# Kernel tuning notes

Hardware: AMD Instinct MI355X
Metric: run time of the kernel (lower is better)

The kernel has to match this reference:

```python
"""Hybrid bidirectional encoder trunk (DEPTH layers) applied to two request groups that share all weights.

Inputs:
  x_prompt   (BATCH, SEQ, D_MODEL)        x_sample   (DEC_BATCH, DEC_SEQ, D_MODEL)
  mem_prompt (BATCH, N_MEM, D_MODEL)      mem_sample (DEC_BATCH, N_MEM, D_MODEL)
  plus per-layer weights stacked along a leading layer axis.
Outputs: (y_prompt (BATCH, SEQ, D_MODEL), y_sample (DEC_BATCH, DEC_SEQ, D_MODEL)).

Layer l:  x += 1/2 SwiGLU1(rms x)
          x += Mixer_l(rms x)
          x += CrossAttn(rms x, rms mem)
          x += 1/2 SwiGLU2(rms x)
Even l: Mixer = [bidirectional S5 (64 groups x 16 ch, 64-dim complex state) | differential attention
        with ALiBi (8 heads)], one combined input projection, one output projection.
Odd l:  Mixer = grouped-query attention (16 q heads / 4 kv heads) with per-head RMS-normalised q, k and
        2-D axial rotary positions on a (ROWS, GRID_W) token grid.
A final RMSNorm ends the trunk.
"""
import math
import jax
import jax.numpy as jnp
from jax import lax

D_MODEL = 2048
BATCH = 1
SEQ = 8192
DEPTH = 4
DEC_BATCH = 1
DEC_SEQ = 16384

N_EVEN = (DEPTH + 1) // 2
N_ODD = DEPTH // 2
EPS = 1e-6
Q_BLOCK = 128
GRID_W = 64
N_MEM = 256
D_FF = 5632

S5_WIDTH = D_MODEL // 2
S5_GROUP = 16
S5_GROUPS = S5_WIDTH // S5_GROUP
S5_STATE = 64
S5_DT_MIN = 1e-3
S5_DT_MAX = 1e-1
S5_LAMBDA_RE_MAX = -1e-4

DIFF_WIDTH = D_MODEL - S5_WIDTH
DIFF_HEAD = 64
DIFF_HEADS = DIFF_WIDTH // (2 * DIFF_HEAD)
DIFF_VHEAD = 2 * DIFF_HEAD
DIFF_SUBLN_EPS = 1e-5
EVEN_IN = S5_WIDTH + 3 * DIFF_WIDTH

GQA_HEAD = 128
GQA_HEADS = D_MODEL // GQA_HEAD
GQA_KV_HEADS = 4
GQA_GROUP = GQA_HEADS // GQA_KV_HEADS
ODD_IN = (GQA_HEADS + 2 * GQA_KV_HEADS) * GQA_HEAD
ROPE_AXIS = GQA_HEAD // 2
ROPE_THETA = 10000.0

X_HEADS = 4
X_HEAD = D_MODEL // X_HEADS


def rmsnorm(x, g, eps=EPS):
    xf = x.astype(jnp.float32)
    y = xf * lax.rsqrt(jnp.mean(xf * xf, axis=-1, keepdims=True) + eps)
    return (y * g.astype(jnp.float32)).astype(x.dtype)


def swiglu(h, w_gu, w_down):
    g, u = jnp.split(h @ w_gu, 2, axis=-1)
    return (jax.nn.silu(g) * u) @ w_down


def alibi_slopes(n):
    return jnp.asarray([2.0 ** (-8.0 * (i + 1) / n) for i in range(n)], dtype=jnp.float32)


def s5_combine(e1, e2):
    a1r, a1i, b1r, b1i = e1
    a2r, a2i, b2r, b2i = e2
    ar = a2r * a1r - a2i * a1i
    ai = a2r * a1i + a2i * a1r
    br = a2r * b1r - a2i * b1i + b2r
    bi = a2r * b1i + a2i * b1r + b2i
    return (ar, ai, br, bi)


def s5_mixer(u, lam_re, lam_im, log_dt, b_re, b_im, c_re, c_im, d_skip, glu_w, glu_b):
    bsz, L, _ = u.shape
    uf = u.astype(jnp.float32).reshape(bsz, L, S5_GROUPS, S5_GROUP)
    y = d_skip.astype(jnp.float32).reshape(S5_GROUPS, S5_GROUP) * uf
    for direction in range(2):
        lr = jnp.minimum(lam_re[direction].astype(jnp.float32), S5_LAMBDA_RE_MAX)
        li = lam_im[direction].astype(jnp.float32)
        dt = jnp.exp(log_dt[direction].astype(jnp.float32))[:, None]
        mag = jnp.exp(lr * dt)
        ab_re = mag * jnp.cos(li * dt)
        ab_im = mag * jnp.sin(li * dt)
        nr = ab_re - 1.0
        den = lr * lr + li * li
        f_re = ((nr * lr + ab_im * li) / den)[..., None]
        f_im = ((ab_im * lr - nr * li) / den)[..., None]
        br = b_re[direction].astype(jnp.float32)
        bi = b_im[direction].astype(jnp.float32)
        bb_re = f_re * br - f_im * bi
        bb_im = f_re * bi + f_im * br
        bu_re = jnp.einsum('blgh,gph->blgp', uf, bb_re)
        bu_im = jnp.einsum('blgh,gph->blgp', uf, bb_im)
        a_re = jnp.broadcast_to(ab_re, bu_re.shape)
        a_im = jnp.broadcast_to(ab_im, bu_im.shape)
        _, _, x_re, x_im = lax.associative_scan(
            s5_combine, (a_re, a_im, bu_re, bu_im), reverse=(direction == 1), axis=1)
        cr = c_re[direction].astype(jnp.float32)
        ci = c_im[direction].astype(jnp.float32)
        y = y + jnp.einsum('blgp,ghp->blgh', x_re, cr) - jnp.einsum('blgp,ghp->blgh', x_im, ci)
    y = y.reshape(bsz, L, S5_WIDTH).astype(u.dtype)
    g = jax.nn.gelu(y)
    return g * jax.nn.sigmoid(g @ glu_w + glu_b)


def diff_attention(q, k, v, lam, lambda_init, subln_g):
    bsz, H, _, L, d = q.shape
    nb = L // Q_BLOCK
    slopes = alibi_slopes(H)
    kpos = jnp.arange(L, dtype=jnp.int32)
    scale = d ** -0.5
    qb = q.reshape(bsz, H, 2, nb, Q_BLOCK, d).transpose(3, 0, 1, 2, 4, 5)
    starts = jnp.arange(nb, dtype=jnp.int32) * Q_BLOCK

    def block(args):
        qi, s0 = args
        qpos = s0 + jnp.arange(Q_BLOCK, dtype=jnp.int32)
        dist = jnp.abs(qpos[:, None] - kpos[None, :]).astype(jnp.float32)
        bias = -slopes[:, None, None] * dist
        s = jnp.einsum('bhmqd,bhmkd->bhmqk', qi, k,
                       preferred_element_type=jnp.float32) * scale + bias[None, :, None]
        p = jax.nn.softmax(s, axis=-1)
        a = p[:, :, 0] - lam * p[:, :, 1]
        return jnp.einsum('bhqk,bhke->bhqe', a.astype(v.dtype), v)

    o = lax.map(block, (qb, starts))
    o = o.transpose(1, 2, 0, 3, 4).reshape(bsz, H, L, 2 * d)
    return rmsnorm(o, subln_g, eps=DIFF_SUBLN_EPS) * (1.0 - lambda_init)


def even_mixer(h, w_in, w_out, lam_re, lam_im, log_dt, b_re, b_im, c_re, c_im, d_skip,
               glu_w, glu_b, lq1, lk1, lq2, lk2, subln_g, layer_idx):
    bsz, L, _ = h.shape
    z = h @ w_in
    u, q, k, v = jnp.split(z, [S5_WIDTH, S5_WIDTH + DIFF_WIDTH, S5_WIDTH + 2 * DIFF_WIDTH], axis=-1)
    ya = s5_mixer(u, lam_re, lam_im, log_dt, b_re, b_im, c_re, c_im, d_skip, glu_w, glu_b)
    q = q.reshape(bsz, L, DIFF_HEADS, 2, DIFF_HEAD).transpose(0, 2, 3, 1, 4)
    k = k.reshape(bsz, L, DIFF_HEADS, 2, DIFF_HEAD).transpose(0, 2, 3, 1, 4)
    v = v.reshape(bsz, L, DIFF_HEADS, DIFF_VHEAD).transpose(0, 2, 1, 3)
    lambda_init = 0.8 - 0.6 * math.exp(-0.3 * layer_idx)
    lam = (jnp.exp(jnp.sum(lq1.astype(jnp.float32) * lk1.astype(jnp.float32)))
           - jnp.exp(jnp.sum(lq2.astype(jnp.float32) * lk2.astype(jnp.float32))) + lambda_init)
    yb = diff_attention(q, k, v, lam, lambda_init, subln_g)
    yb = yb.transpose(0, 2, 1, 3).reshape(bsz, L, DIFF_WIDTH)
    return jnp.concatenate([ya, yb.astype(ya.dtype)], axis=-1) @ w_out


def axial_rope_tables(L):
    rows = L // GRID_W
    r = jnp.repeat(jnp.arange(rows, dtype=jnp.float32), GRID_W)
    c = jnp.tile(jnp.arange(GRID_W, dtype=jnp.float32), rows)
    inv = ROPE_THETA ** (-jnp.arange(0, ROPE_AXIS, 2, dtype=jnp.float32) / ROPE_AXIS)
    ang = jnp.stack([r[:, None] * inv, c[:, None] * inv], axis=1)
    return jnp.cos(ang), jnp.sin(ang)


def apply_axial_rope(x, cos, sin):
    xs = x.astype(jnp.float32).reshape(x.shape[:-1] + (2, 2, ROPE_AXIS // 2))
    x1 = xs[..., 0, :]
    x2 = xs[..., 1, :]
    o1 = x1 * cos - x2 * sin
    o2 = x2 * cos + x1 * sin
    return jnp.stack([o1, o2], axis=-2).reshape(x.shape).astype(x.dtype)


def gqa_attention(q, k, v):
    bsz, hk, g, L, d = q.shape
    nb = L // Q_BLOCK
    scale = d ** -0.5
    qb = q.reshape(bsz, hk, g, nb, Q_BLOCK, d).transpose(3, 0, 1, 2, 4, 5)

    def block(qi):
        s = jnp.einsum('bhgqd,bhkd->bhgqk', qi, k, preferred_element_type=jnp.float32) * scale
        p = jax.nn.softmax(s, axis=-1)
        return jnp.einsum('bhgqk,bhkd->bhgqd', p.astype(v.dtype), v)

    o = lax.map(block, qb)
    return o.transpose(1, 2, 3, 0, 4, 5).reshape(bsz, hk, g, L, d)


def odd_mixer(h, w_in, w_out, q_g, k_g, cos, sin):
    bsz, L, _ = h.shape
    z = h @ w_in
    q, k, v = jnp.split(z, [GQA_HEADS * GQA_HEAD, (GQA_HEADS + GQA_KV_HEADS) * GQA_HEAD], axis=-1)
    q = rmsnorm(q.reshape(bsz, L, GQA_HEADS, GQA_HEAD), q_g).transpose(0, 2, 1, 3)
    k = rmsnorm(k.reshape(bsz, L, GQA_KV_HEADS, GQA_HEAD), k_g).transpose(0, 2, 1, 3)
    v = v.reshape(bsz, L, GQA_KV_HEADS, GQA_HEAD).transpose(0, 2, 1, 3)
    q = apply_axial_rope(q, cos, sin).reshape(bsz, GQA_KV_HEADS, GQA_GROUP, L, GQA_HEAD)
    k = apply_axial_rope(k, cos, sin)
    o = gqa_attention(q, k, v)
    o = o.transpose(0, 3, 1, 2, 4).reshape(bsz, L, D_MODEL)
    return o @ w_out


def cross_attention(h, m, w_q, w_kv, w_o):
    bsz, L, _ = h.shape
    n = m.shape[1]
    q = (h @ w_q).reshape(bsz, L, X_HEADS, X_HEAD)
    k, v = jnp.split(m @ w_kv, 2, axis=-1)
    k = k.reshape(bsz, n, X_HEADS, X_HEAD)
    v = v.reshape(bsz, n, X_HEADS, X_HEAD)
    s = jnp.einsum('blhd,bnhd->bhln', q, k, preferred_element_type=jnp.float32) * (X_HEAD ** -0.5)
    p = jax.nn.softmax(s, axis=-1)
    o = jnp.einsum('bhln,bnhd->blhd', p.astype(v.dtype), v).reshape(bsz, L, D_MODEL)
    return o @ w_o


def encoder(x, mem, p):
    L = x.shape[1]
    cos, sin = axial_rope_tables(L)
    for l in range(DEPTH):
        x = x + 0.5 * swiglu(rmsnorm(x, p['ffn1_norm'][l]), p['ffn1_w_gu'][l], p['ffn1_w_down'][l])
        h = rmsnorm(x, p['mix_norm'][l])
        if l % 2 == 0:
            e = l // 2
            x = x + even_mixer(h, p['even_w_in'][e], p['even_w_out'][e],
                               p['s5_lambda_re'][e], p['s5_lambda_im'][e], p['s5_log_dt'][e],
                               p['s5_b_re'][e], p['s5_b_im'][e], p['s5_c_re'][e], p['s5_c_im'][e],
                               p['s5_d'][e], p['s5_glu_w'][e], p['s5_glu_b'][e],
                               p['diff_lambda_q1'][e], p['diff_lambda_k1'][e],
                               p['diff_lambda_q2'][e], p['diff_lambda_k2'][e],
                               p['diff_subln'][e], l)
        else:
            o = l // 2
            x = x + odd_mixer(h, p['odd_w_in'][o], p['odd_w_out'][o],
                              p['gqa_q_norm'][o], p['gqa_k_norm'][o], cos, sin)
        x = x + cross_attention(rmsnorm(x, p['cross_norm'][l]), rmsnorm(mem, p['mem_norm'][l]),
                                p['cross_w_q'][l], p['cross_w_kv'][l], p['cross_w_o'][l])
        x = x + 0.5 * swiglu(rmsnorm(x, p['ffn2_norm'][l]), p['ffn2_w_gu'][l], p['ffn2_w_down'][l])
    return rmsnorm(x, p['final_norm'])


def _dense(k, shape, fan_in):
    return jax.random.normal(k, shape, jnp.float32) * (fan_in ** -0.5)


def _gain(k, shape):
    return 1.0 + 0.02 * jax.random.normal(k, shape, jnp.float32)


def setup_inputs(seed: int = 0) -> dict:
    key = jax.random.key(seed)
    ks = list(jax.random.split(key, 48))
    G, P, H = S5_GROUPS, S5_STATE, S5_GROUP
    n_idx = jnp.arange(P, dtype=jnp.float32)
    d = {}
    d['x_prompt'] = jax.random.normal(ks[0], (BATCH, SEQ, D_MODEL), jnp.float32)
    d['x_sample'] = jax.random.normal(ks[1], (DEC_BATCH, DEC_SEQ, D_MODEL), jnp.float32)
    d['mem_prompt'] = jax.random.normal(ks[2], (BATCH, N_MEM, D_MODEL), jnp.float32)
    d['mem_sample'] = jax.random.normal(ks[3], (DEC_BATCH, N_MEM, D_MODEL), jnp.float32)
    d['ffn1_norm'] = _gain(ks[4], (DEPTH, D_MODEL))
    d['ffn1_w_gu'] = _dense(ks[5], (DEPTH, D_MODEL, 2 * D_FF), D_MODEL)
    d['ffn1_w_down'] = _dense(ks[6], (DEPTH, D_FF, D_MODEL), D_FF)
    d['mix_norm'] = _gain(ks[7], (DEPTH, D_MODEL))
    d['even_w_in'] = _dense(ks[8], (N_EVEN, D_MODEL, EVEN_IN), D_MODEL)
    d['even_w_out'] = _dense(ks[9], (N_EVEN, D_MODEL, D_MODEL), D_MODEL)
    d['s5_lambda_re'] = -0.5 + 0.01 * jax.random.normal(ks[10], (N_EVEN, 2, G, P), jnp.float32)
    d['s5_lambda_im'] = math.pi * n_idx + 0.01 * jax.random.normal(ks[11], (N_EVEN, 2, G, P), jnp.float32)
    d['s5_log_dt'] = jax.random.uniform(ks[12], (N_EVEN, 2, G), jnp.float32,
                                        math.log(S5_DT_MIN), math.log(S5_DT_MAX))
    d['s5_b_re'] = _dense(ks[13], (N_EVEN, 2, G, P, H), 2 * H)
    d['s5_b_im'] = _dense(ks[14], (N_EVEN, 2, G, P, H), 2 * H)
    d['s5_c_re'] = _dense(ks[15], (N_EVEN, 2, G, H, P), 2 * P)
    d['s5_c_im'] = _dense(ks[16], (N_EVEN, 2, G, H, P), 2 * P)
    d['s5_d'] = jax.random.normal(ks[17], (N_EVEN, S5_WIDTH), jnp.float32)
    d['s5_glu_w'] = _dense(ks[18], (N_EVEN, S5_WIDTH, S5_WIDTH), S5_WIDTH)
    d['s5_glu_b'] = 0.01 * jax.random.normal(ks[19], (N_EVEN, S5_WIDTH), jnp.float32)
    d['diff_lambda_q1'] = 0.1 * jax.random.normal(ks[20], (N_EVEN, DIFF_HEAD), jnp.float32)
    d['diff_lambda_k1'] = 0.1 * jax.random.normal(ks[21], (N_EVEN, DIFF_HEAD), jnp.float32)
    d['diff_lambda_q2'] = 0.1 * jax.random.normal(ks[22], (N_EVEN, DIFF_HEAD), jnp.float32)
    d['diff_lambda_k2'] = 0.1 * jax.random.normal(ks[23], (N_EVEN, DIFF_HEAD), jnp.float32)
    d['diff_subln'] = _gain(ks[24], (N_EVEN, DIFF_VHEAD))
    d['odd_w_in'] = _dense(ks[25], (N_ODD, D_MODEL, ODD_IN), D_MODEL)
    d['odd_w_out'] = _dense(ks[26], (N_ODD, D_MODEL, D_MODEL), D_MODEL)
    d['gqa_q_norm'] = _gain(ks[27], (N_ODD, GQA_HEAD))
    d['gqa_k_norm'] = _gain(ks[28], (N_ODD, GQA_HEAD))
    d['cross_norm'] = _gain(ks[29], (DEPTH, D_MODEL))
    d['mem_norm'] = _gain(ks[30], (DEPTH, D_MODEL))
    d['cross_w_q'] = _dense(ks[31], (DEPTH, D_MODEL, D_MODEL), D_MODEL)
    d['cross_w_kv'] = _dense(ks[32], (DEPTH, D_MODEL, 2 * D_MODEL), D_MODEL)
    d['cross_w_o'] = _dense(ks[33], (DEPTH, D_MODEL, D_MODEL), D_MODEL)
    d['ffn2_norm'] = _gain(ks[34], (DEPTH, D_MODEL))
    d['ffn2_w_gu'] = _dense(ks[35], (DEPTH, D_MODEL, 2 * D_FF), D_MODEL)
    d['ffn2_w_down'] = _dense(ks[36], (DEPTH, D_FF, D_MODEL), D_FF)
    d['final_norm'] = _gain(ks[37], (D_MODEL,))
    return d


def reference(x_prompt, x_sample, mem_prompt, mem_sample,
              ffn1_norm, ffn1_w_gu, ffn1_w_down, mix_norm,
              even_w_in, even_w_out, s5_lambda_re, s5_lambda_im, s5_log_dt,
              s5_b_re, s5_b_im, s5_c_re, s5_c_im, s5_d, s5_glu_w, s5_glu_b,
              diff_lambda_q1, diff_lambda_k1, diff_lambda_q2, diff_lambda_k2, diff_subln,
              odd_w_in, odd_w_out, gqa_q_norm, gqa_k_norm,
              cross_norm, mem_norm, cross_w_q, cross_w_kv, cross_w_o,
              ffn2_norm, ffn2_w_gu, ffn2_w_down, final_norm):
    p = dict(ffn1_norm=ffn1_norm, ffn1_w_gu=ffn1_w_gu, ffn1_w_down=ffn1_w_down, mix_norm=mix_norm,
             even_w_in=even_w_in, even_w_out=even_w_out, s5_lambda_re=s5_lambda_re,
             s5_lambda_im=s5_lambda_im, s5_log_dt=s5_log_dt, s5_b_re=s5_b_re, s5_b_im=s5_b_im,
             s5_c_re=s5_c_re, s5_c_im=s5_c_im, s5_d=s5_d, s5_glu_w=s5_glu_w, s5_glu_b=s5_glu_b,
             diff_lambda_q1=diff_lambda_q1, diff_lambda_k1=diff_lambda_k1,
             diff_lambda_q2=diff_lambda_q2, diff_lambda_k2=diff_lambda_k2, diff_subln=diff_subln,
             odd_w_in=odd_w_in, odd_w_out=odd_w_out, gqa_q_norm=gqa_q_norm, gqa_k_norm=gqa_k_norm,
             cross_norm=cross_norm, mem_norm=mem_norm, cross_w_q=cross_w_q, cross_w_kv=cross_w_kv,
             cross_w_o=cross_w_o, ffn2_norm=ffn2_norm, ffn2_w_gu=ffn2_w_gu, ffn2_w_down=ffn2_w_down,
             final_norm=final_norm)
    y_prompt = encoder(x_prompt, mem_prompt, p)
    y_sample = encoder(x_sample, mem_sample, p)
    return (y_prompt, y_sample)
```

## Files before the change

### kernel.hip

```cpp
#include <hip/hip_runtime.h>
#include <cstdio>
#include <cstdint>

#define GAS __attribute__((address_space(1)))
#define LAS __attribute__((address_space(3)))
typedef unsigned short bf16_t;
typedef short bf16x8 __attribute__((ext_vector_type(8)));
typedef short s16x4 __attribute__((ext_vector_type(4)));
typedef float f32x2 __attribute__((ext_vector_type(2)));
typedef float f32x4 __attribute__((ext_vector_type(4)));
typedef float f32x8 __attribute__((ext_vector_type(8)));
typedef float f32x16 __attribute__((ext_vector_type(16)));
typedef unsigned u32x2 __attribute__((ext_vector_type(2)));
typedef unsigned u32x4 __attribute__((ext_vector_type(4)));
typedef GAS unsigned gu32;
#define RLX_AGENT __ATOMIC_RELAXED, __HIP_MEMORY_SCOPE_AGENT
#define LDS_WAIT() asm volatile("s_waitcnt lgkmcnt(0)" ::: "memory")
#define VM_WAIT() asm volatile("s_waitcnt vmcnt(0)" ::: "memory")
#define SBAR() __builtin_amdgcn_sched_barrier(0)

__device__ __forceinline__ unsigned cvt_pk_bf16(float lo, float hi) { unsigned r; asm volatile("v_cvt_pk_bf16_f32 %0, %1, %2" : "=v"(r) : "v"(lo), "v"(hi)); return r; }
__device__ __forceinline__ float bf2f(unsigned short b) { return __uint_as_float(((unsigned)b) << 16); }
__device__ __forceinline__ float bflo(unsigned w) { return __uint_as_float(w << 16); }
__device__ __forceinline__ float bfhi(unsigned w) { return __uint_as_float(w & 0xffff0000u); }
__device__ __forceinline__ unsigned short f2bf(float f) { unsigned u = __float_as_uint(f); return (unsigned short)((u + 0x7fffu + ((u >> 16) & 1u)) >> 16); }
__device__ __forceinline__ float fast_rcp(float x) { return __builtin_amdgcn_rcpf(x); }
__device__ __forceinline__ float fast_exp2(float x) { return __builtin_amdgcn_exp2f(x); }
__device__ __forceinline__ float sigmoidf_fast(float x) { return fast_rcp(1.0f + fast_exp2(-1.4426950408889634f * x)); }
__device__ __forceinline__ float silu_f(float x) { return x * sigmoidf_fast(x); }
__device__ __forceinline__ float gelu_tanh_f(float y) { const float z = y + 0.044715f * y * y * y; return y * fast_rcp(1.0f + fast_exp2(-2.3022081982f * z)); }
__device__ __forceinline__ float wave_sum(float v) {
#pragma unroll
    for (int o = 1; o < 64; o <<= 1) v += __shfl_xor(v, o);
    return v;
}

#define XB_TMO      128
#define XB_XCNT(j)  (256  + 64 * (j))
#define XB_XSUB(j)  (1280 + 64 * (j))
#define XB_XGEN(j)  (2304 + 64 * (j))
#define XB_TOP      3328
#define XB_TOPGEN   3392
#define XCD_BAR_WORDS 3456
#define XB_SPIN_CAP (1u << 22)

__device__ __forceinline__ unsigned xb_ld(unsigned* p)              { return __hip_atomic_load(p, __ATOMIC_RELAXED, __HIP_MEMORY_SCOPE_AGENT); }
__device__ __forceinline__ unsigned xb_add(unsigned* p, unsigned v) { return __hip_atomic_fetch_add(p, v, __ATOMIC_RELAXED, __HIP_MEMORY_SCOPE_AGENT); }
__device__ __forceinline__ unsigned xb_xcc_id() { return (unsigned)__builtin_amdgcn_s_getreg((3 << 11) | 20) & 0xFu; }
#define XB_SPIN(cond, bar) do { unsigned _sp = 0; while (cond) { __builtin_amdgcn_s_sleep(1); \
    if ((++_sp & 255u) == 0u) { if (xb_ld(&(bar)[XB_TMO])) break; if (_sp > XB_SPIN_CAP) { atomicAdd(&(bar)[XB_TMO], 1u); break; } } } } while (0)

struct XcdBarrier { unsigned* bar; unsigned x; volatile LAS unsigned* st; };

__device__ __forceinline__ XcdBarrier xcd_barrier_post(unsigned* bar, volatile LAS unsigned* st) {
    XcdBarrier b; b.bar = bar; b.x = xb_xcc_id(); b.st = st;
    if (threadIdx.x == 0) (void)xb_add(&bar[XB_XCNT(b.x)], 1u);
    return b;
}
__device__ __forceinline__ void xcd_barrier_complete(unsigned* bar, unsigned x, unsigned& nloc, unsigned& nx) {
    const unsigned G = gridDim.x * gridDim.y * gridDim.z;
    unsigned sum, cnt, mine, sp = 0u;
    for (;;) {
        sum = 0u; cnt = 0u; mine = 0u;
#pragma unroll
        for (unsigned j = 0; j < 16; ++j) { const unsigned c = xb_ld(&bar[XB_XCNT(j)]); sum += c; cnt += (c > 0u) ? 1u : 0u; mine = (j == x) ? c : mine; }
        if (sum == G) break;
        __builtin_amdgcn_s_sleep(1);
        if ((++sp & 255u) == 0u) { if (xb_ld(&bar[XB_TMO])) break; if (sp > XB_SPIN_CAP) { atomicAdd(&bar[XB_TMO], 1u); break; } }
    }
    nloc = mine > 0u ? mine : 1u; nx = cnt > 0u ? cnt : 1u;
}
__device__ __forceinline__ void xcd_barrier(const XcdBarrier& b) {
    asm volatile("s_waitcnt vmcnt(0)" ::: "memory");
    __syncthreads();
    if (threadIdx.x == 0) {
        unsigned* bar = b.bar;
        __builtin_amdgcn_s_waitcnt(0);
        unsigned nloc = b.st[0], nx = b.st[1];
        if (nloc == 0u) { xcd_barrier_complete(bar, b.x, nloc, nx); b.st[0] = nloc; b.st[1] = nx; }
        const unsigned old = xb_add(&bar[XB_XSUB(b.x)], 1u);
        const unsigned gen = old / nloc;
        if (old + 1u == (gen + 1u) * nloc) {
            __builtin_amdgcn_fence(__ATOMIC_RELEASE, "agent");
            asm volatile("s_waitcnt vmcnt(0)" ::: "memory");
            const unsigned og = xb_add(&bar[XB_TOP], 1u);
            const unsigned tg = og / nx;
            if (og + 1u == (tg + 1u) * nx) xb_add(&bar[XB_TOPGEN], 1u);
            else XB_SPIN(xb_ld(&bar[XB_TOPGEN]) == tg, bar);
            __builtin_amdgcn_fence(__ATOMIC_ACQUIRE, "agent");
            xb_add(&bar[XB_XGEN(b.x)], 1u);
            asm volatile("s_waitcnt vmcnt(0)" ::: "memory");
        } else {
            XB_SPIN(xb_ld(&bar[XB_XGEN(b.x)]) == gen, bar);
            __builtin_amdgcn_fence(__ATOMIC_ACQUIRE, "agent");
            asm volatile("s_waitcnt vmcnt(0)" ::: "memory");
        }
    }
    __syncthreads();
}

namespace pg8 {
constexpr int BM = 256, BK = 64, HALF = 128, HTB = HALF * BK * 2, STAGE_BYTES = 8 * HTB, NXCD = 8, WGM = 8;
__host__ __device__ __forceinline__ int lds_byte(int r, int c) { const int st = (r >> 4) * 2 + (c >> 5), rr = r & 15, cc = c & 31, ob = rr * 64 + cc * 2; return st * 1024 + (ob ^ (((ob >> 9) & 1) << 5)); }
__host__ __device__ __forceinline__ void stage_rc(int b, int& R, int& C) { const int st = b / 1024, sb = b % 1024, swz = sb ^ (((sb >> 9) & 1) << 5); R = (st >> 1) * 16 + swz / 64; C = (st & 1) * 32 + (swz % 64) / 2; }
__host__ __device__ __forceinline__ int perm32(int rho) { const int n = rho >> 4, i = rho & 15; return 8 * (i >> 2) + 4 * n + (i & 3); }

struct Unit { int pm, pn, z; };
struct Enum {
    int nM, nN, nZ, nwg, G, c;
    __device__ __forceinline__ void init(int nM_, int nN_, int nZ_, int G_, int c_) { nM = nM_; nN = nN_; nZ = nZ_; nwg = nM * nN * nZ; G = G_; c = c_; }
    __device__ __forceinline__ bool next(int i, Unit& u) const {
        const long L = (long)i * G + c; if (L >= nwg) return false;
        int wgid = (int)L; { const int q = nwg / NXCD, r = nwg % NXCD, xcd = wgid % NXCD, off = wgid / NXCD; wgid = (xcd < r ? xcd * (q + 1) : r * (q + 1) + (xcd - r) * q) + off; }
        const int per = nM * nN; u.z = wgid / per; wgid -= u.z * per;
        const int nig = WGM * nN, gid = wgid / nig, fm = gid * WGM, gsz = (nM - fm) < WGM ? (nM - fm) : WGM;
        u.pm = fm + ((wgid % nig) % gsz); u.pn = (wgid % nig) / gsz; return true;
    }
};

template <class Epi, class Sched>
__device__ __forceinline__ void gemm_phase(LAS unsigned char* lds, const int lda, const int ldb, const int K, const Sched& S, const Epi& E, const int tid) {
    const int wid = __builtin_amdgcn_readfirstlane(tid >> 6), lane = tid & 63, wr = wid >> 2, wc = wid & 3, fr = lane & 15, fq = lane >> 4;
    const int nt = K / BK;
    unsigned voffA[2], voffB[2];
#pragma unroll
    for (int i = 0; i < 2; ++i) { int R, C; stage_rc(tid * 16 + i * 8192, R, C); const int Rb = Epi::PERM ? ((R & ~31) + perm32(R & 31)) : R;
        voffA[i] = (unsigned)(R * lda + C) * 2u; voffB[i] = (unsigned)(Rb * ldb + C) * 2u; }
    const size_t kstep = (size_t)(BK * 2);
    const size_t hstepA = (size_t)HALF * lda * 2, hstepB = (size_t)HALF * ldb * 2;
    const unsigned ldsw = (unsigned)wid * 1024u;
    const int aoff = lds_byte(wr * 64 + fr, fq * 8), boff = lds_byte(wc * 32 + fr, fq * 8);
#define PG8_SA(b, h) (((b) * 2 + (h)) * HTB)
#define PG8_SB(b, h) ((4 + (b) * 2 + (h)) * HTB)
#define PG8_STAGE(bufoff, gbase, voff) do { _Pragma("unroll") for (int _i = 0; _i < 2; ++_i) \
        __builtin_amdgcn_global_load_lds((const unsigned*)((const char*)(gbase) + (voff)[_i]), (LAS unsigned*)(lds + (bufoff) + ldsw + _i * 8192), 16, 0, 0); } while (0)
#define PG8_LDA(dst, b, h) do { _Pragma("unroll") for (int m = 0; m < 4; ++m) _Pragma("unroll") for (int k = 0; k < 2; ++k) dst[m][k] = *(const LAS bf16x8*)(lds + PG8_SA(b, h) + aoff + m * 2048 + k * 1024); } while (0)
#define PG8_LDB(dst, b, h) do { _Pragma("unroll") for (int n = 0; n < 2; ++n) _Pragma("unroll") for (int k = 0; k < 2; ++k) dst[n][k] = *(const LAS bf16x8*)(lds + PG8_SB(b, h) + boff + n * 2048 + k * 1024); } while (0)
#define PG8_MMA(ai, bj, At, Bt) do { __builtin_amdgcn_s_setprio(1); _Pragma("unroll") for (int m = 0; m < 4; ++m) _Pragma("unroll") for (int n = 0; n < 2; ++n) _Pragma("unroll") for (int k = 0; k < 2; ++k) \
        acc[ai][bj][m][n] = __builtin_amdgcn_mfma_f32_16x16x32_bf16(Bt[n][k], At[m][k], acc[ai][bj][m][n], 0, 0, 0); __builtin_amdgcn_s_setprio(0); } while (0)
#define PG8_WAIT_V(n) asm volatile("s_waitcnt vmcnt(" #n ")" ::: "memory")
#define PG8_WAIT_L(n) asm volatile("s_waitcnt lgkmcnt(" #n ")" ::: "memory")
#define PG8_BAR __builtin_amdgcn_s_barrier()
#define PG8_SCHED __builtin_amdgcn_sched_barrier(0)
    Unit cur, nxt; int ui = 0;
    if (!S.next(0, cur)) return;
    f32x4 acc[2][2][4][2];
#pragma unroll
    for (int a = 0; a < 2; ++a)
#pragma unroll
        for (int b = 0; b < 2; ++b)
#pragma unroll
            for (int m = 0; m < 4; ++m)
#pragma unroll
                for (int n = 0; n < 2; ++n) acc[a][b][m][n] = (f32x4){0.f, 0.f, 0.f, 0.f};
    bf16x8 At[4][2], B0[2][2], B1[2][2];
    const char* cA = S.a_base(cur); const char* cB = S.b_base(cur);
    {
        PG8_STAGE(PG8_SB(0, 0), cB, voffB); PG8_STAGE(PG8_SB(0, 1), cB + hstepB, voffB); PG8_STAGE(PG8_SA(0, 0), cA, voffA); PG8_STAGE(PG8_SA(0, 1), cA + hstepA, voffA);
        if (wr == 1) PG8_BAR;
        PG8_WAIT_V(2); PG8_BAR;
        PG8_STAGE(PG8_SB(1, 0), cB + kstep, voffB); PG8_STAGE(PG8_SA(1, 0), cA + kstep, voffA); PG8_STAGE(PG8_SB(1, 1), cB + hstepB + kstep, voffB);
        PG8_WAIT_V(6); PG8_BAR;
    }
    for (;;) {
        if constexpr (Epi::PREFETCH) E.prefetch(lds, cur, ui, wid, lane);
        const bool has_next = S.next(ui + 1, nxt);
        const char* nA = has_next ? S.a_base(nxt) : cA; const char* nB = has_next ? S.b_base(nxt) : cB;
        for (int t = 0; t < nt; t += 2) {
            const bool last = (t == nt - 2);
            const char* a1 = cA + (size_t)(t + 1) * kstep;
            const char* a2 = last ? nA : cA + (size_t)(t + 2) * kstep; const char* b2 = last ? nB : cB + (size_t)(t + 2) * kstep;
            const char* a3 = a2 + kstep; const char* b3 = b2 + kstep;
            PG8_LDB(B0, 0, 0); PG8_LDB(B1, 0, 1); PG8_SCHED; PG8_LDA(At, 0, 0); PG8_STAGE(PG8_SA(1, 1), a1 + hstepA, voffA);
            PG8_WAIT_V(8); PG8_WAIT_L(0); PG8_BAR; PG8_MMA(0, 0, At, B0); PG8_MMA(0, 1, At, B1); PG8_BAR; PG8_SCHED;
            PG8_LDA(At, 0, 1); PG8_STAGE(PG8_SB(0, 0), b2, voffB); PG8_STAGE(PG8_SB(0, 1), b2 + hstepB, voffB); PG8_STAGE(PG8_SA(0, 0), a2, voffA);
            PG8_WAIT_V(8); PG8_WAIT_L(0); PG8_BAR; PG8_MMA(1, 0, At, B0); PG8_MMA(1, 1, At, B1); PG8_BAR; PG8_SCHED;
            PG8_LDB(B0, 1, 0); PG8_LDB(B1, 1, 1); PG8_SCHED; PG8_LDA(At, 1, 0); PG8_STAGE(PG8_SA(0, 1), a2 + hstepA, voffA);
            PG8_WAIT_V(8); PG8_WAIT_L(0); PG8_BAR; PG8_MMA(0, 0, At, B0); PG8_MMA(0, 1, At, B1); PG8_BAR; PG8_SCHED;
            PG8_LDA(At, 1, 1); PG8_STAGE(PG8_SB(1, 0), b3, voffB); PG8_STAGE(PG8_SB(1, 1), b3 + hstepB, voffB); PG8_STAGE(PG8_SA(1, 0), a3, voffA);
            PG8_WAIT_V(8); PG8_WAIT_L(0); PG8_BAR; PG8_MMA(1, 0, At, B0); PG8_MMA(1, 1, At, B1); PG8_BAR; PG8_SCHED;
        }
        if (wr == 0) PG8_BAR;
        E(acc, cur, wr, wc, fr, fq, ui);
        if (!has_next) break;
#pragma unroll
        for (int a = 0; a < 2; ++a)
#pragma unroll
            for (int b = 0; b < 2; ++b)
#pragma unroll
                for (int m = 0; m < 4; ++m)
#pragma unroll
                    for (int n = 0; n < 2; ++n) acc[a][b][m][n] = (f32x4){0.f, 0.f, 0.f, 0.f};
        cur = nxt; cA = nA; cB = nB; ++ui;
        if (wr == 1) PG8_BAR;
    }
    PG8_WAIT_V(0);
    PG8_BAR;
#undef PG8_SA
#undef PG8_SB
#undef PG8_STAGE
#undef PG8_LDA
#undef PG8_LDB
#undef PG8_MMA
#undef PG8_WAIT_V
#undef PG8_WAIT_L
#undef PG8_BAR
#undef PG8_SCHED
}
}

constexpr int DM = 2048, T_P = 8192, T_S = 16384, TT = T_P + T_S, DEPTH = 4, NMEM = 256, DFF = 5632;
constexpr int S5W = 1024, S5G = 64, S5H = 16, S5P = 64, LC = 32, NCH = TT / LC, NCH_P = T_P / LC;
constexpr int S5K1 = LC * S5H  , S5NS = 4 * S5P  , S5K2 = S5K1 + S5NS  ;
constexpr int EVEN_IN = 4096, ODD_IN = 3072, ZLD = 3072;
constexpr float EPS = 1e-6f, SUBLN_EPS = 1e-5f;
constexpr int NWAVES = 8, NTHREADS = 512;

enum { I_XP = 0, I_XS, I_MP, I_MS, I_F1N, I_F1GU, I_F1D, I_MIXN, I_EWIN, I_EWOUT, I_LRE, I_LIM, I_LDT, I_BRE, I_BIM, I_CRE, I_CIM, I_S5D, I_GLUW, I_GLUB,
       I_LQ1, I_LK1, I_LQ2, I_LK2, I_SUBLN, I_OWIN, I_OWOUT, I_QN, I_KN, I_CN, I_MN, I_CWQ, I_CWKV, I_CWO, I_F2N, I_F2GU, I_F2D, I_FINN, N_IN };

constexpr size_t MiB = 1u << 20;
constexpr size_t WS_CTL = 0, CTL_BYTES = 2 * MiB;
constexpr size_t WS_WGU = 2 * MiB;
constexpr size_t SZ_WGU = (size_t)2 * DFF * DM * 2;
constexpr size_t WS_WD = WS_WGU + 8 * SZ_WGU;
constexpr size_t SZ_WD = (size_t)DM * DFF * 2;
constexpr size_t WS_WINE = WS_WD + 8 * SZ_WD;
constexpr size_t SZ_WINE = (size_t)EVEN_IN * DM * 2;
constexpr size_t WS_WOUTE = WS_WINE + 2 * SZ_WINE;
constexpr size_t SZ_SQ = (size_t)DM * DM * 2;
constexpr size_t WS_GLU = WS_WOUTE + 2 * SZ_SQ;
constexpr size_t SZ_GLU = (size_t)S5W * S5W * 2;
constexpr size_t WS_WINO = WS_GLU + 2 * SZ_GLU;
constexpr size_t SZ_WINO = (size_t)ODD_IN * DM * 2;
constexpr size_t WS_WOUTO = WS_WINO + 2 * SZ_WINO;
constexpr size_t WS_KF = WS_WOUTO + 2 * SZ_SQ;
constexpr size_t SZ_KF = (size_t)1024 * DM * 2;
constexpr size_t WS_VWT = WS_KF + 8 * SZ_KF;
constexpr size_t WS_WST = WS_VWT + 8 * SZ_KF;
constexpr size_t SZ_WST = (size_t)S5NS * S5K1 * 2;
constexpr size_t WS_TG = WS_WST + 2 * 64 * SZ_WST;
constexpr size_t SZ_TG = (size_t)S5K1 * S5K2 * 2;
constexpr size_t WS_HB = WS_TG + 2 * 64 * SZ_TG;
constexpr size_t SZ_HB = (size_t)TT * DM * 2;
constexpr size_t WS_MISC = WS_HB + SZ_HB;
constexpr size_t MISC_ROPE = 0, MISC_AL = 65536  , MISC_LAM = 65536 + 131072  , MISC_PSS = 262144  ;
constexpr size_t WS_POOL = WS_MISC + MiB;
constexpr size_t PL_ACT = 0;
constexpr size_t PL_Z = 0;
constexpr size_t PL_UX = 144 * MiB;
constexpr size_t PL_SST = 216 * MiB;
constexpr size_t PL_GB = 264 * MiB;
constexpr size_t PL_CAT = 312 * MiB;
constexpr size_t PL_STASH = 408 * MiB;
constexpr size_t PL_CS = 0;
constexpr size_t PL_CP = 96 * MiB;
constexpr size_t PL_WQB = 0;
constexpr size_t PL_WKVT = 32 * MiB;
constexpr size_t PL_WOT = 96 * MiB;
constexpr size_t PL_MEMN = 128 * MiB;
constexpr size_t PL_KVB = 136 * MiB;
constexpr size_t POOL_BYTES = 440 * MiB;
constexpr size_t WS_END = WS_POOL + POOL_BYTES;

constexpr int CW_BAR = 4096;
constexpr int CW_DBG = 1024;
constexpr int CW_QKB = 2048;
constexpr int CW_QUEUE = 2304;

constexpr int EXCH_OFF = 131072  , PSSB_OFF = 139264  , RING_BYTES = 155648, MISC_OFF = RING_BYTES + 320, LDS_BYTES = 159744;

struct Args { const float* in[N_IN]; float* out; unsigned char* ws; int ph_lo, ph_hi, li, pad; };
struct Frame {
    LAS unsigned char* lds; char* ldsg;
    volatile LAS unsigned* MISC;
    int tid, lane, wave, G, bid;
    const float* const* in; float* x; unsigned char* ws;
};
#define WSP(off) (F.ws + (off))
#define POOLP(off) (F.ws + WS_POOL + (off))

struct ZNone { __device__ __forceinline__ size_t aoff(int) const { return 0; } __device__ __forceinline__ size_t boff(int) const { return 0; } };
struct ZLin { size_t as, bs; __device__ __forceinline__ size_t aoff(int z) const { return (size_t)z * as; } __device__ __forceinline__ size_t boff(int z) const { return (size_t)z * bs; } };
struct ZKv { __device__ __forceinline__ size_t aoff(int z) const { return (size_t)z * (256 * 2048 * 2); } __device__ __forceinline__ size_t boff(int z) const { return (size_t)(z >> 1) * ((size_t)4096 * 2048 * 2); } };
struct ZKf { __device__ __forceinline__ size_t aoff(int z) const { return (size_t)(z >> 2) * ((size_t)256 * 4096 * 2) + (size_t)(z & 3) * 1024; }
             __device__ __forceinline__ size_t boff(int z) const { return (size_t)(z >> 3) * ((size_t)2048 * 2048 * 2) + (size_t)(z & 3) * 1024; } };
struct ZVw { __device__ __forceinline__ size_t aoff(int z) const { return (size_t)(z >> 3) * ((size_t)2048 * 2048 * 2) + (size_t)(z & 3) * 1024; }
             __device__ __forceinline__ size_t boff(int z) const { return (size_t)(z >> 2) * ((size_t)256 * 4096 * 2) + 4096 + (size_t)(z & 3) * 1024; } };
template <class ZM>
struct Sched : pg8::Enum {
    const char* A; const char* B; size_t atile, btile; int split; size_t bseq; ZM zm;
    __device__ __forceinline__ const char* a_base(const pg8::Unit& u) const { return A + (size_t)u.pm * atile + zm.aoff(u.z); }
    __device__ __forceinline__ const char* b_base(const pg8::Unit& u) const { return B + (size_t)u.pn * btile + zm.boff(u.z) + (u.pm >= split ? bseq : 0); }
};
template <class ZM>
__device__ __forceinline__ Sched<ZM> make_sched(const Frame& F, const void* A, int lda, const void* B, int ldb, int M, int N, int nZ, ZM zm) {
    Sched<ZM> S; S.init(M / 256, N / 256, nZ, F.G, F.bid); S.A = (const char*)A; S.B = (const char*)B; S.atile = (size_t)256 * lda * 2; S.btile = (size_t)256 * ldb * 2;
    S.split = 1 << 30; S.bseq = 0; S.zm = zm; return S;
}

typedef f32x4 Acc[2][2][4][2];
__device__ __forceinline__ unsigned char* fresh_ws(unsigned char* ws) { asm volatile("" : "+s"(ws)); return ws; }
__device__ __forceinline__ void pss_prefetch(LAS unsigned char* lds, const unsigned char* ws, int pm, int par, int wid, int lane) {
    const unsigned char* src = ws + WS_MISC + MISC_PSS + (size_t)pm * 8192 + wid * 1024 + lane * 16;
    __builtin_amdgcn_global_load_lds((const unsigned*)src, (LAS unsigned*)(lds + PSSB_OFF + (par & 1) * 8192 + wid * 1024), 16, 0, 0);
}
__device__ __forceinline__ void row_rstd_lds(const LAS unsigned char* lds, int par, int rloc0, float (&rs)[2][4]) {
    const LAS unsigned char* b = lds + PSSB_OFF + (par & 1) * 8192;
#pragma unroll
    for (int ai = 0; ai < 2; ++ai)
#pragma unroll
        for (int m = 0; m < 4; ++m) { const f32x4 a = *(const LAS f32x4*)(b + (rloc0 + ai * 128 + m * 16) * 32), c = *(const LAS f32x4*)(b + (rloc0 + ai * 128 + m * 16) * 32 + 16);
            rs[ai][m] = 1.0f / sqrtf((((a.x + a.y) + (a.z + a.w)) + ((c.x + c.y) + (c.z + c.w))) * (1.f / DM) + EPS); }
}
__device__ __forceinline__ void row_rstd(const float* PSS, int row0, float (&rs)[2][4]) {
#pragma unroll
    for (int ai = 0; ai < 2; ++ai)
#pragma unroll
        for (int m = 0; m < 4; ++m) { const f32x4 a = *(const f32x4*)(PSS + (size_t)(row0 + ai * 128 + m * 16) * 8), b = *(const f32x4*)(PSS + (size_t)(row0 + ai * 128 + m * 16) * 8 + 4);
            rs[ai][m] = 1.0f / sqrtf((((a.x + a.y) + (a.z + a.w)) + ((b.x + b.y) + (b.z + b.w))) * (1.f / DM) + EPS); }
}
struct EpiSwiglu { static constexpr bool PERM = true, PREFETCH = true; unsigned char* ws; int ldc; LAS unsigned char* lds;
    __device__ __forceinline__ void prefetch(LAS unsigned char* l, const pg8::Unit& u, int par, int wid, int lane) const { pss_prefetch(l, ws, u.pm, par, wid, lane); }
    __device__ __forceinline__ void operator()(Acc& acc, const pg8::Unit& u, int wr, int wc, int fr, int fq, int par) const {
        const int row0 = u.pm * 256 + wr * 64 + fr, col0 = u.pn * 128 + wc * 32 + 8 * fq;
        unsigned char* w_ = fresh_ws(ws); bf16_t* O = (bf16_t*)(w_ + WS_POOL + PL_ACT);
        float rs[2][4]; row_rstd_lds(lds, par, wr * 64 + fr, rs);
#pragma unroll
        for (int ai = 0; ai < 2; ++ai)
#pragma unroll
            for (int m = 0; m < 4; ++m) { const f32x4 g0 = acc[ai][0][m][0] * rs[ai][m], g1 = acc[ai][0][m][1] * rs[ai][m], u0 = acc[ai][1][m][0] * rs[ai][m], u1 = acc[ai][1][m][1] * rs[ai][m];
                u32x4 w; w.x = cvt_pk_bf16(silu_f(g0[0]) * u0[0], silu_f(g0[1]) * u0[1]); w.y = cvt_pk_bf16(silu_f(g0[2]) * u0[2], silu_f(g0[3]) * u0[3]);
                w.z = cvt_pk_bf16(silu_f(g1[0]) * u1[0], silu_f(g1[1]) * u1[1]); w.w = cvt_pk_bf16(silu_f(g1[2]) * u1[2], silu_f(g1[3]) * u1[3]);
                *(u32x4*)(O + (size_t)(row0 + ai * 128 + m * 16) * ldc + col0) = w; }
    }
};
struct EpiResidNorm { static constexpr bool PERM = false, PREFETCH = false; float* X; float scale; unsigned char* ws; LAS float* red;
    __device__ __forceinline__ void operator()(Acc& acc, const pg8::Unit& u, int wr, int wc, int fr, int fq, int par) const {
        const int row0 = u.pm * 256 + wr * 64 + fr, col0 = u.pn * 256 + wc * 32 + 4 * fq;
        unsigned char* w_ = fresh_ws(ws); bf16_t* XB = (bf16_t*)(w_ + WS_HB); float* PSS = (float*)(w_ + WS_MISC + MISC_PSS);
#pragma unroll
        for (int ai = 0; ai < 2; ++ai) {
            f32x4 xv[4][2][2];
#pragma unroll
            for (int m = 0; m < 4; ++m) { const float* rp = X + (size_t)(row0 + ai * 128 + m * 16) * DM + col0;
#pragma unroll
                for (int bj = 0; bj < 2; ++bj)
#pragma unroll
                    for (int n = 0; n < 2; ++n) xv[m][bj][n] = *(const f32x4*)(rp + bj * 128 + n * 16); }
#pragma unroll
            for (int m = 0; m < 4; ++m) { const size_t ro = (size_t)(row0 + ai * 128 + m * 16) * DM + col0; float* rp = X + ro; bf16_t* bp = XB + ro; float s = 0.f;
#pragma unroll
                for (int bj = 0; bj < 2; ++bj)
#pragma unroll
                    for (int n = 0; n < 2; ++n) { const f32x4 v = xv[m][bj][n] + acc[ai][bj][m][n] * scale; *(f32x4*)(rp + bj * 128 + n * 16) = v;
                        u32x2 w; w.x = cvt_pk_bf16(v[0], v[1]); w.y = cvt_pk_bf16(v[2], v[3]); *(u32x2*)(bp + bj * 128 + n * 16) = w;
                        s += (v[0] * v[0] + v[1] * v[1]) + (v[2] * v[2] + v[3] * v[3]); }
                s += __shfl_xor(s, 16); s += __shfl_xor(s, 32);
                if (fq == 0) red[(ai * 128 + wr * 64 + m * 16 + fr) * 4 + wc] = s; }
            asm volatile("" ::: "memory"); }
        asm volatile("s_waitcnt lgkmcnt(0)" ::: "memory"); __builtin_amdgcn_s_barrier(); asm volatile("" ::: "memory");
        const int t = (wr * 4 + wc) * 64 + fq * 16 + fr;
        if (t < 256) { const f32x4 r4 = *(const LAS f32x4*)(red + t * 4); PSS[(size_t)(u.pm * 256 + t) * 8 + u.pn] = (r4.x + r4.y) + (r4.z + r4.w); }
    }
};
template <int MODE> struct EpiBf16 { static constexpr bool PERM = true, PREFETCH = (MODE == 1); bf16_t* O; int ldc; size_t zhi, zlo; int zshift; const float* aux; unsigned char* ws; LAS unsigned char* lds;
    __device__ __forceinline__ void prefetch(LAS unsigned char* l, const pg8::Unit& u, int par, int wid, int lane) const { pss_prefetch(l, ws, u.pm, par, wid, lane); }
    __device__ __forceinline__ void operator()(Acc& acc, const pg8::Unit& u, int wr, int wc, int fr, int fq, int par) const {
        bf16_t* base = O + (size_t)(u.z >> zshift) * zhi + (size_t)(u.z & ((1 << zshift) - 1)) * zlo;
        const int row0 = u.pm * 256 + wr * 64 + fr, col0 = u.pn * 256 + wc * 32 + 8 * fq;
        float rs[2][4]; if (MODE == 1) row_rstd_lds(lds, par, wr * 64 + fr, rs);
        f32x4 cs[2][2]; if (MODE == 2) {
#pragma unroll
            for (int bj = 0; bj < 2; ++bj)
#pragma unroll
                for (int n = 0; n < 2; ++n) cs[bj][n] = *(const f32x4*)(aux + (size_t)(u.z >> 3) * DM + col0 + bj * 128 + 4 * n); }
#pragma unroll
        for (int ai = 0; ai < 2; ++ai)
#pragma unroll
            for (int m = 0; m < 4; ++m) { bf16_t* rp = base + (size_t)(row0 + ai * 128 + m * 16) * ldc + col0;
#pragma unroll
                for (int bj = 0; bj < 2; ++bj) { f32x4 v0 = acc[ai][bj][m][0], v1 = acc[ai][bj][m][1];
                    if (MODE == 1) { v0 = v0 * rs[ai][m]; v1 = v1 * rs[ai][m]; }
                    if (MODE == 2) { v0 = v0 * cs[bj][0]; v1 = v1 * cs[bj][1]; }
                    u32x4 w; w.x = cvt_pk_bf16(v0[0], v0[1]); w.y = cvt_pk_bf16(v0[2], v0[3]); w.z = cvt_pk_bf16(v1[0], v1[1]); w.w = cvt_pk_bf16(v1[2], v1[3]);
                    *(u32x4*)(rp + bj * 128) = w; } }
    }
};
struct EpiWinEven { static constexpr bool PERM = true, PREFETCH = true; unsigned char* ws; LAS unsigned char* lds;
    __device__ __forceinline__ void prefetch(LAS unsigned char* l, const pg8::Unit& u, int par, int wid, int lane) const { pss_prefetch(l, ws, u.pm, par, wid, lane); }
    __device__ __forceinline__ void operator()(Acc& acc, const pg8::Unit& u, int wr, int wc, int fr, int fq, int par) const {
        const int row0 = u.pm * 256 + wr * 64 + fr, col0 = u.pn * 256 + wc * 32 + 8 * fq;
        unsigned char* w_ = fresh_ws(ws); bf16_t* UX = (bf16_t*)(w_ + WS_POOL + PL_UX); bf16_t* Z = (bf16_t*)(w_ + WS_POOL + PL_Z);
        float rs[2][4]; row_rstd_lds(lds, par, wr * 64 + fr, rs);
#pragma unroll
        for (int ai = 0; ai < 2; ++ai)
#pragma unroll
            for (int m = 0; m < 4; ++m) { const int row = row0 + ai * 128 + m * 16;
#pragma unroll
                for (int bj = 0; bj < 2; ++bj) { const f32x4 v0 = acc[ai][bj][m][0] * rs[ai][m], v1 = acc[ai][bj][m][1] * rs[ai][m]; const int col = col0 + bj * 128;
                    u32x4 w; w.x = cvt_pk_bf16(v0[0], v0[1]); w.y = cvt_pk_bf16(v0[2], v0[3]); w.z = cvt_pk_bf16(v1[0], v1[1]); w.w = cvt_pk_bf16(v1[2], v1[3]);
                    bf16_t* p;
                    if (u.pn < 4) { const int g = col >> 4, h0 = col & 15, c = row >> 5, i = row & 31; p = UX + ((size_t)(g * NCH + c) * S5K2 + i * 16 + h0); }
                    else p = Z + (size_t)row * ZLD + (col - 1024);
                    *(u32x4*)p = w; } }
    }
};
struct EpiF32 { static constexpr bool PERM = false, PREFETCH = false; float* O; int ldc; size_t zs;
    __device__ __forceinline__ void operator()(Acc& acc, const pg8::Unit& u, int wr, int wc, int fr, int fq, int par) const {
        float* base = O + (size_t)u.z * zs; const int row0 = u.pm * 256 + wr * 64 + fr, col0 = u.pn * 256 + wc * 32 + 4 * fq;
#pragma unroll
        for (int ai = 0; ai < 2; ++ai)
#pragma unroll
            for (int m = 0; m < 4; ++m) { float* rp = base + (size_t)(row0 + ai * 128 + m * 16) * ldc + col0;
#pragma unroll
                for (int bj = 0; bj < 2; ++bj)
#pragma unroll
                    for (int n = 0; n < 2; ++n) *(f32x4*)(rp + bj * 128 + n * 16) = acc[ai][bj][m][n]; }
    }
};
struct EpiS5Out { static constexpr bool PERM = true, PREFETCH = false; bf16_t* GB;
    __device__ __forceinline__ void operator()(Acc& acc, const pg8::Unit& u, int wr, int wc, int fr, int fq, int par) const {
        const int row0 = u.pm * 256 + wr * 64 + fr, col0 = u.pn * 256 + wc * 32 + 8 * fq;
#pragma unroll
        for (int ai = 0; ai < 2; ++ai)
#pragma unroll
            for (int m = 0; m < 4; ++m) { const int c = row0 + ai * 128 + m * 16;
#pragma unroll
                for (int bj = 0; bj < 2; ++bj) { const f32x4 v0 = acc[ai][bj][m][0], v1 = acc[ai][bj][m][1]; const int col = col0 + bj * 128, i = col >> 4, h0 = col & 15;
                    u32x4 w; w.x = cvt_pk_bf16(gelu_tanh_f(v0[0]), gelu_tanh_f(v0[1])); w.y = cvt_pk_bf16(gelu_tanh_f(v0[2]), gelu_tanh_f(v0[3]));
                    w.z = cvt_pk_bf16(gelu_tanh_f(v1[0]), gelu_tanh_f(v1[1])); w.w = cvt_pk_bf16(gelu_tanh_f(v1[2]), gelu_tanh_f(v1[3]));
                    *(u32x4*)(GB + (size_t)(c * LC + i) * S5W + u.z * 16 + h0) = w; } }
    }
};
struct EpiGlu { static constexpr bool PERM = true, PREFETCH = false; const bf16_t* GB; const float* bias; bf16_t* O;
    __device__ __forceinline__ void operator()(Acc& acc, const pg8::Unit& u, int wr, int wc, int fr, int fq, int par) const {
        const int row0 = u.pm * 256 + wr * 64 + fr, col0 = u.pn * 256 + wc * 32 + 8 * fq;
        f32x4 bv[2][2];
#pragma unroll
        for (int bj = 0; bj < 2; ++bj)
#pragma unroll
            for (int n = 0; n < 2; ++n) bv[bj][n] = *(const f32x4*)(bias + col0 + bj * 128 + 4 * n);
#pragma unroll
        for (int ai = 0; ai < 2; ++ai)
#pragma unroll
            for (int m = 0; m < 4; ++m) { const int row = row0 + ai * 128 + m * 16;
#pragma unroll
                for (int bj = 0; bj < 2; ++bj) { const f32x4 v0 = acc[ai][bj][m][0] + bv[bj][0], v1 = acc[ai][bj][m][1] + bv[bj][1]; const int col = col0 + bj * 128;
                    const u32x4 g = *(const u32x4*)(GB + (size_t)row * S5W + col);
                    u32x4 w; w.x = cvt_pk_bf16(bflo(g.x) * sigmoidf_fast(v0[0]), bfhi(g.x) * sigmoidf_fast(v0[1])); w.y = cvt_pk_bf16(bflo(g.y) * sigmoidf_fast(v0[2]), bfhi(g.y) * sigmoidf_fast(v0[3]));
                    w.z = cvt_pk_bf16(bflo(g.z) * sigmoidf_fast(v1[0]), bfhi(g.z) * sigmoidf_fast(v1[1])); w.w = cvt_pk_bf16(bflo(g.w) * sigmoidf_fast(v1[2]), bfhi(g.w) * sigmoidf_fast(v1[3]));
                    *(u32x4*)(O + (size_t)row * DM + col) = w; } }
    }
};

struct EpiCrossSm { static constexpr bool PERM = true, PREFETCH = true; unsigned char* ws; LAS f32x2* red; LAS unsigned char* lds;
    __device__ __forceinline__ void prefetch(LAS unsigned char* l, const pg8::Unit& u, int par, int wid, int lane) const { pss_prefetch(l, ws, u.pm, par, wid, lane); }
    __device__ __forceinline__ void operator()(Acc& acc, const pg8::Unit& u, int wr, int wc, int fr, int fq, int par) const {
        constexpr float C = 0.04419417382415922f * 1.4426950408889634f;
        const int row0 = u.pm * 256 + wr * 64 + fr, col0 = u.pn * 256 + wc * 32 + 8 * fq;
        unsigned char* w_ = fresh_ws(ws); bf16_t* O = (bf16_t*)(w_ + WS_POOL + PL_CP);
        float rs[2][4]; row_rstd_lds(lds, par, wr * 64 + fr, rs);
        float mw[2][4];
#pragma unroll
        for (int ai = 0; ai < 2; ++ai)
#pragma unroll
            for (int m = 0; m < 4; ++m) { const float k = rs[ai][m] * C; float mx = -3.0e38f;
#pragma unroll
                for (int bj = 0; bj < 2; ++bj)
#pragma unroll
                    for (int n = 0; n < 2; ++n) { f32x4 v = acc[ai][bj][m][n] * k; acc[ai][bj][m][n] = v; mx = fmaxf(fmaxf(mx, fmaxf(v[0], v[1])), fmaxf(v[2], v[3])); }
                mx = fmaxf(mx, __shfl_xor(mx, 16)); mx = fmaxf(mx, __shfl_xor(mx, 32)); float s = 0.f;
#pragma unroll
                for (int bj = 0; bj < 2; ++bj)
#pragma unroll
                    for (int n = 0; n < 2; ++n) { f32x4 v = acc[ai][bj][m][n]; v[0] = fast_exp2(v[0] - mx); v[1] = fast_exp2(v[1] - mx); v[2] = fast_exp2(v[2] - mx); v[3] = fast_exp2(v[3] - mx); acc[ai][bj][m][n] = v; s += (v[0] + v[1]) + (v[2] + v[3]); }
                s += __shfl_xor(s, 16); s += __shfl_xor(s, 32); mw[ai][m] = mx;
                if (fq == 0) red[(ai * 128 + wr * 64 + m * 16 + fr) * 4 + wc] = (f32x2){mx, s}; }
        asm volatile("s_waitcnt lgkmcnt(0)" ::: "memory"); __builtin_amdgcn_s_barrier(); asm volatile("" ::: "memory");
#pragma unroll
        for (int ai = 0; ai < 2; ++ai)
#pragma unroll
            for (int m = 0; m < 4; ++m) { const LAS f32x2* rr = red + (ai * 128 + wr * 64 + m * 16 + fr) * 4; const f32x2 r0 = rr[0], r1 = rr[1], r2 = rr[2], r3 = rr[3];
                const float M = fmaxf(fmaxf(r0.x, r1.x), fmaxf(r2.x, r3.x));
                const float tot = (r0.y * fast_exp2(r0.x - M) + r1.y * fast_exp2(r1.x - M)) + (r2.y * fast_exp2(r2.x - M) + r3.y * fast_exp2(r3.x - M));
                const float f = fast_exp2(mw[ai][m] - M) * fast_rcp(tot);
                bf16_t* rp = O + (size_t)(row0 + ai * 128 + m * 16) * 1024 + col0;
#pragma unroll
                for (int bj = 0; bj < 2; ++bj) { const f32x4 v0 = acc[ai][bj][m][0] * f, v1 = acc[ai][bj][m][1] * f;
                    u32x4 w; w.x = cvt_pk_bf16(v0[0], v0[1]); w.y = cvt_pk_bf16(v0[2], v0[3]); w.z = cvt_pk_bf16(v1[0], v1[1]); w.w = cvt_pk_bf16(v1[2], v1[3]);
                    *(u32x4*)(rp + bj * 128) = w; } }
    }
};

template <int MODE>
__device__ __forceinline__ void transpose_item(const float* W, int K, int N, bf16_t* WT, LAS float* scr, int item, int lane, const float* gain = nullptr) {
    const int nblk = N / 32, kb = item / nblk, nb = item % nblk, k0 = 64 * kb, n0 = 32 * nb;
#pragma unroll 8
    for (int i = 0; i < 32; ++i) { const int kk = 2 * i + (lane >> 5); scr[kk * 33 + (lane & 31)] = W[(size_t)(k0 + kk) * N + n0 + (lane & 31)]; }
    LDS_WAIT(); asm volatile("" ::: "memory");
    const int c = lane & 7;
    f32x4 g0 = (f32x4){1.f, 1.f, 1.f, 1.f}, g1 = g0; if (gain) { g0 = *(const f32x4*)(gain + k0 + 8 * c); g1 = *(const f32x4*)(gain + k0 + 8 * c + 4); }
    int r0;
    if (MODE == 1) { r0 = (n0 < DFF) ? (256 * (n0 / 128) + (n0 % 128)) : (256 * ((n0 - DFF) / 128) + 128 + ((n0 - DFF) % 128)); } else r0 = n0;
#pragma unroll
    for (int j = 0; j < 4; ++j) { const int n = (lane >> 3) + 8 * j; const LAS float* s = scr + (8 * c) * 33 + n;
        u32x4 o; o.x = cvt_pk_bf16(s[0 * 33] * g0.x, s[1 * 33] * g0.y); o.y = cvt_pk_bf16(s[2 * 33] * g0.z, s[3 * 33] * g0.w); o.z = cvt_pk_bf16(s[4 * 33] * g1.x, s[5 * 33] * g1.y); o.w = cvt_pk_bf16(s[6 * 33] * g1.z, s[7 * 33] * g1.w);
        *(u32x4*)(WT + (size_t)(r0 + n) * K + k0 + 8 * c) = o; }
    LDS_WAIT(); asm volatile("" ::: "memory");
}
__device__ __forceinline__ void convert_rows(const float* src, bf16_t* dst, size_t n8, size_t gtid, size_t gthreads) {
    for (size_t i = gtid; i < n8; i += gthreads) { const f32x4 a = *(const f32x4*)(src + i * 8), b = *(const f32x4*)(src + i * 8 + 4);
        u32x4 o; o.x = cvt_pk_bf16(a[0], a[1]); o.y = cvt_pk_bf16(a[2], a[3]); o.z = cvt_pk_bf16(b[0], b[1]); o.w = cvt_pk_bf16(b[2], b[3]); *(u32x4*)(dst + i * 8) = o; }
}

__device__ __forceinline__ void rms_row_to_bf16(const float* xrow, const float* g, bf16_t* orow, float* xcopy, int lane) {
    const f32x4* xr = (const f32x4*)xrow + lane;
    f32x4 v[8]; float s = 0.f;
#pragma unroll
    for (int j = 0; j < 8; ++j) { v[j] = xr[64 * j]; s += (v[j].x * v[j].x + v[j].y * v[j].y) + (v[j].z * v[j].z + v[j].w * v[j].w); }
    if (xcopy) {
#pragma unroll
        for (int j = 0; j < 8; ++j) ((f32x4*)xcopy + lane)[64 * j] = v[j]; }
    const float rstd = 1.0f / sqrtf(wave_sum(s) * (1.f / DM) + EPS);
    const f32x4* gr = (const f32x4*)g + lane;
    u32x2* o8 = (u32x2*)orow + lane;
#pragma unroll
    for (int j = 0; j < 8; ++j) { const f32x4 gg = gr[64 * j]; u32x2 w; w.x = cvt_pk_bf16(v[j].x * rstd * gg.x, v[j].y * rstd * gg.y); w.y = cvt_pk_bf16(v[j].z * rstd * gg.z, v[j].w * rstd * gg.w); o8[64 * j] = w; }
}
__device__ __forceinline__ void norm_phase(const Frame& F, const float* g) {
    const int gw = F.bid * NWAVES + F.wave, NGW = F.G * NWAVES; bf16_t* HB = (bf16_t*)WSP(WS_HB);
    for (int m = gw; m < TT; m += NGW) rms_row_to_bf16(F.x + (size_t)m * DM, g, HB + (size_t)m * DM, nullptr, F.lane);
}
__device__ __forceinline__ void final_norm_phase(const Frame& F, const float* g) {
    const int gw = F.bid * NWAVES + F.wave, NGW = F.G * NWAVES;
    for (int m = gw; m < TT; m += NGW) {
        f32x4* xr = (f32x4*)(F.x + (size_t)m * DM) + F.lane; f32x4 v[8]; float s = 0.f;
#pragma unroll
        for (int j = 0; j < 8; ++j) { v[j] = xr[64 * j]; s += (v[j].x * v[j].x + v[j].y * v[j].y) + (v[j].z * v[j].z + v[j].w * v[j].w); }
        const float rstd = 1.0f / sqrtf(wave_sum(s) * (1.f / DM) + EPS); const f32x4* gr = (const f32x4*)g + F.lane;
#pragma unroll
        for (int j = 0; j < 8; ++j) { const f32x4 gg = gr[64 * j]; xr[64 * j] = v[j] * rstd * gg; }
    }
}

__device__ __forceinline__ void s5_precompute_group(const Frame& F, int e, int g) {
    LAS float* L = (LAS float*)F.lds;
    LAS float* apow = L;
    LAS float* bb = apow + 8448;
    LAS float* cc = bb + 4096;
    LAS float* km = cc + 4096;
    LAS float* dsk = km + 16384;
    const float* lre = F.in[I_LRE], *lim = F.in[I_LIM], *ldt = F.in[I_LDT], *bre = F.in[I_BRE], *bim = F.in[I_BIM], *cre = F.in[I_CRE], *cim = F.in[I_CIM], *dsk_g = F.in[I_S5D];
    const int tid = F.tid;
    for (int idx = tid; idx < 2 * 64 * 33; idx += NTHREADS) { const int k = idx % 33, p = (idx / 33) % 64, dir = idx / (33 * 64);
        const size_t pi = ((size_t)(e * 2 + dir) * S5G + g) * S5P + p; const float lr = fminf(lre[pi], -1e-4f), li = lim[pi], dt = expf(ldt[(e * 2 + dir) * S5G + g]);
        const float mag = expf(lr * dt * (float)k); float sn, cs; sincosf(li * dt * (float)k, &sn, &cs); apow[idx * 2] = mag * cs; apow[idx * 2 + 1] = mag * sn; }
    for (int idx = tid; idx < 2 * 64 * 16; idx += NTHREADS) { const int h = idx % 16, p = (idx / 16) % 64, dir = idx / 1024;
        const size_t pi = ((size_t)(e * 2 + dir) * S5G + g) * S5P + p; const float lr = fminf(lre[pi], -1e-4f), li = lim[pi], dt = expf(ldt[(e * 2 + dir) * S5G + g]);
        const float mag = expf(lr * dt); float sn, cs; sincosf(li * dt, &sn, &cs); const float ar = mag * cs, ai = mag * sn, nr = ar - 1.0f, den = lr * lr + li * li;
        const float fr = (nr * lr + ai * li) / den, fi = (ai * lr - nr * li) / den; const float br = bre[pi * 16 + h], bi = bim[pi * 16 + h];
        bb[idx * 2] = fr * br - fi * bi; bb[idx * 2 + 1] = fr * bi + fi * br; }
    for (int idx = tid; idx < 2 * 16 * 64; idx += NTHREADS) { const int p = idx % 64, h = (idx / 64) % 16, dir = idx / 1024;
        const size_t ci = (((size_t)(e * 2 + dir) * S5G + g) * S5H + h) * S5P + p; cc[idx * 2] = cre[ci]; cc[idx * 2 + 1] = cim[ci]; }
    if (tid < 16) dsk[tid] = dsk_g[e * S5W + g * 16 + tid];
    LDS_WAIT(); __syncthreads();
    for (int idx = tid; idx < 2 * 32 * 256; idx += NTHREADS) { const int hp = idx & 15, h = (idx >> 4) & 15, k = (idx >> 8) & 31, dir = idx >> 13; float s = 0.f;
        for (int p = 0; p < 64; ++p) { const float cr = cc[((dir * 16 + h) * 64 + p) * 2], ci = cc[((dir * 16 + h) * 64 + p) * 2 + 1], ar = apow[((dir * 64 + p) * 33 + k) * 2], ai = apow[((dir * 64 + p) * 33 + k) * 2 + 1];
            const float br = bb[((dir * 64 + p) * 16 + hp) * 2], bi = bb[((dir * 64 + p) * 16 + hp) * 2 + 1]; const float wr = cr * ar - ci * ai, wi = cr * ai + ci * ar; s += wr * br - wi * bi; }
        km[idx] = s; }
    LDS_WAIT(); __syncthreads();
    bf16_t* WST = (bf16_t*)WSP(WS_WST) + (size_t)(e * 64 + g) * (S5NS * S5K1);
    bf16_t* TG = (bf16_t*)WSP(WS_TG) + (size_t)(e * 64 + g) * (S5K1 * S5K2);
    for (int idx = tid; idx < S5NS * S5K1 / 2; idx += NTHREADS) { const int k2 = (idx % (S5K1 / 2)) * 2, n = idx / (S5K1 / 2); const int dir = n >> 7, p = (n >> 1) & 63, ri = n & 1; const int j = k2 >> 4, hp = k2 & 15;
        const int ex = dir == 0 ? (LC - 1 - j) : j; const float ar = apow[((dir * 64 + p) * 33 + ex) * 2], ai = apow[((dir * 64 + p) * 33 + ex) * 2 + 1];
        float v[2];
#pragma unroll
        for (int q = 0; q < 2; ++q) { const float br = bb[((dir * 64 + p) * 16 + hp + q) * 2], bi = bb[((dir * 64 + p) * 16 + hp + q) * 2 + 1]; v[q] = ri == 0 ? (ar * br - ai * bi) : (ar * bi + ai * br); }
        *(unsigned*)(WST + (size_t)n * S5K1 + k2) = cvt_pk_bf16(v[0], v[1]); }
    for (int idx = tid; idx < S5K1 * S5K2 / 2; idx += NTHREADS) { const int k2 = (idx % (S5K2 / 2)) * 2, n = idx / (S5K2 / 2); const int i = n >> 4, h = n & 15; float v[2];
        if (k2 < S5K1) { const int j = k2 >> 4, hp = k2 & 15;
#pragma unroll
            for (int q = 0; q < 2; ++q) { float s = 0.f; if (j <= i) s += km[((0 * 32 + (i - j)) * 16 + h) * 16 + hp + q]; if (j >= i) s += km[((1 * 32 + (j - i)) * 16 + h) * 16 + hp + q]; if (i == j && h == hp + q) s += dsk[h]; v[q] = s; }
        } else { const int nn = k2 - S5K1, dir = nn >> 7, p = (nn >> 1) & 63; const int ex = dir == 0 ? (i + 1) : (LC - i);
            const float ar = apow[((dir * 64 + p) * 33 + ex) * 2], ai = apow[((dir * 64 + p) * 33 + ex) * 2 + 1], cr = cc[((dir * 16 + h) * 64 + p) * 2], ci = cc[((dir * 16 + h) * 64 + p) * 2 + 1];
            v[0] = cr * ar - ci * ai; v[1] = -(cr * ai + ci * ar); }
        *(unsigned*)(TG + (size_t)n * S5K2 + k2) = cvt_pk_bf16(v[0], v[1]); }
    f32x2* AL = (f32x2*)(WSP(WS_MISC) + MISC_AL);
    if (tid < 128) { const int dir = tid >> 6, p = tid & 63; AL[((e * 2 + dir) * 64 + g) * 64 + p] = (f32x2){apow[((dir * 64 + p) * 33 + LC) * 2], apow[((dir * 64 + p) * 33 + LC) * 2 + 1]}; }
    __syncthreads();
}

__device__ __forceinline__ void s5_scan_phase(const Frame& F, int e) {
    const int gt = F.bid * NTHREADS + F.tid;
    if (gt >= 2 * 2 * 64 * 64) return;
    const int p = gt & 63, g = (gt >> 6) & 63, dir = (gt >> 12) & 1, seq = gt >> 13;
    const float* SST = (const float*)POOLP(PL_SST); bf16_t* UX = (bf16_t*)POOLP(PL_UX);
    const f32x2 aL = ((const f32x2*)(WSP(WS_MISC) + MISC_AL))[((e * 2 + dir) * 64 + g) * 64 + p];
    const int c0 = seq ? NCH_P : 0, c1 = seq ? NCH : NCH_P, n = c1 - c0;
    float xr = 0.f, xi = 0.f;
    const int step = dir == 0 ? 1 : -1; int c = dir == 0 ? c0 : c1 - 1;
    for (int it = 0; it < n; it += 8) {
        f32x2 s[8];
#pragma unroll
        for (int q = 0; q < 8; ++q) s[q] = *(const f32x2*)(SST + ((size_t)(c + q * step) * 64 + g) * 256 + dir * 128 + 2 * p);
#pragma unroll
        for (int q = 0; q < 8; ++q) { *(unsigned*)(UX + ((size_t)g * NCH + (c + q * step)) * S5K2 + S5K1 + dir * 128 + 2 * p) = cvt_pk_bf16(xr, xi);
            const float nr = aL.x * xr - aL.y * xi + s[q].x, ni = aL.x * xi + aL.y * xr + s[q].y; xr = nr; xi = ni; }
        c += 8 * step;
    }
}

__device__ __forceinline__ void qk_prep_phase(const Frame& F, int o) {
    bf16_t* Z = (bf16_t*)POOLP(PL_Z); const float* rope = (const float*)(WSP(WS_MISC) + MISC_ROPE);
    const float* qg = F.in[I_QN] + o * 128, *kg = F.in[I_KN] + o * 128;
    const int sub = F.lane >> 4, j = F.lane & 15;
    const long nrows = (long)TT * 20, gq = ((long)F.bid * NWAVES + F.wave) * 4 + sub, nq = (long)F.G * NWAVES * 4;
    for (long r = gq; r < nrows; r += nq) {
        const int t = (int)(r / 20), hh = (int)(r % 20);
        bf16_t* p = Z + (size_t)t * ZLD + (hh < 16 ? hh * 128 : 2048 + (hh - 16) * 128) + j * 8;
        const u32x4 w = *(const u32x4*)p; float v[8] = {bflo(w.x), bfhi(w.x), bflo(w.y), bfhi(w.y), bflo(w.z), bfhi(w.z), bflo(w.w), bfhi(w.w)};
        float s = 0.f;
#pragma unroll
        for (int q = 0; q < 8; ++q) s += v[q] * v[q];
        s += __shfl_xor(s, 1); s += __shfl_xor(s, 2); s += __shfl_xor(s, 4); s += __shfl_xor(s, 8);
        const float rstd = 1.0f / sqrtf(s * (1.f / 128.f) + EPS); const float* gg = (hh < 16 ? qg : kg) + j * 8;
        const int tl = t < T_P ? t : t - T_P; const int pos = (j < 8) ? (tl >> 6) : (tl & 63);
        const float* rp = rope + ((size_t)pos * 32 + 8 * (j & 3)) * 2;
        float o[8];
#pragma unroll
        for (int q = 0; q < 8; ++q) { const float x = v[q] * rstd * gg[q]; const float y = __shfl_xor(x, 4); const float cs = rp[2 * q], sn = rp[2 * q + 1];
            o[q] = (j & 4) ? (x * cs + y * sn) : (x * cs - y * sn); }
        u32x4 ow; ow.x = cvt_pk_bf16(o[0], o[1]); ow.y = cvt_pk_bf16(o[2], o[3]); ow.z = cvt_pk_bf16(o[4], o[5]); ow.w = cvt_pk_bf16(o[6], o[7]);
        *(u32x4*)p = ow;
    }
}

__device__ __forceinline__ void cross_softmax_phase(const Frame& F) {
    const float* CS = (const float*)POOLP(PL_CS); bf16_t* CP = (bf16_t*)POOLP(PL_CP);
    const long nrows = (long)TT * 4, gw = (long)F.bid * NWAVES + F.wave, NGW = (long)F.G * NWAVES;
    constexpr float C = 0.04419417382415922f * 1.4426950408889634f;
    for (long r = gw; r < nrows; r += NGW) {
        const f32x4 v = *((const f32x4*)(CS + r * 256) + F.lane);
        float m = fmaxf(fmaxf(v.x, v.y), fmaxf(v.z, v.w));
#pragma unroll
        for (int o = 1; o < 64; o <<= 1) m = fmaxf(m, __shfl_xor(m, o));
        const float e0 = fast_exp2((v.x - m) * C), e1 = fast_exp2((v.y - m) * C), e2 = fast_exp2((v.z - m) * C), e3 = fast_exp2((v.w - m) * C);
        const float inv = fast_rcp(wave_sum((e0 + e1) + (e2 + e3)));
        u32x2 w; w.x = cvt_pk_bf16(e0 * inv, e1 * inv); w.y = cvt_pk_bf16(e2 * inv, e3 * inv);
        *((u32x2*)(CP + r * 256) + F.lane) = w;
    }
}

__device__ __forceinline__ void prologue_phase(const Frame& F) {
    LAS float* scr = (LAS float*)(F.lds + F.wave * 16384);
    const int gw = F.bid * NWAVES + F.wave, NGW = F.G * NWAVES;
    constexpr int IT_GU = (DM / 64) * (2 * DFF / 32), IT_D = (DFF / 64) * (DM / 32), IT_WINE = (DM / 64) * (EVEN_IN / 32), IT_SQ = (DM / 64) * (DM / 32), IT_GLU = (S5W / 64) * (S5W / 32),
                  IT_WINO = (DM / 64) * (ODD_IN / 32), IT_KV = (DM / 64) * (2 * DM / 32);
    constexpr int N_GU = 8 * IT_GU, N_D = 8 * IT_D, N_WINE = 2 * IT_WINE, N_WOUTE = 2 * IT_SQ, N_GLU = 2 * IT_GLU, N_WINO = 2 * IT_WINO, N_WOUTO = 2 * IT_SQ, N_KV = 4 * IT_KV, N_WO = 4 * IT_SQ;
    constexpr int NITEMS = N_GU + N_D + N_WINE + N_WOUTE + N_GLU + N_WINO + N_WOUTO + N_KV + N_WO;
    for (int it = gw; it < NITEMS; it += NGW) {
        int r = it;
        if (r < N_GU) { const int w = r / IT_GU, l = w >> 1, f = w & 1; transpose_item<1>(F.in[f ? I_F2GU : I_F1GU] + (size_t)l * DM * 2 * DFF, DM, 2 * DFF, (bf16_t*)WSP(WS_WGU + w * SZ_WGU), scr, r % IT_GU, F.lane, F.in[f ? I_F2N : I_F1N] + l * DM); continue; } r -= N_GU;
        if (r < N_D) { const int w = r / IT_D, l = w >> 1, f = w & 1; transpose_item<0>(F.in[f ? I_F2D : I_F1D] + (size_t)l * DFF * DM, DFF, DM, (bf16_t*)WSP(WS_WD + w * SZ_WD), scr, r % IT_D, F.lane); continue; } r -= N_D;
        if (r < N_WINE) { const int e = r / IT_WINE; transpose_item<0>(F.in[I_EWIN] + (size_t)e * DM * EVEN_IN, DM, EVEN_IN, (bf16_t*)WSP(WS_WINE + e * SZ_WINE), scr, r % IT_WINE, F.lane, F.in[I_MIXN] + (2 * e) * DM); continue; } r -= N_WINE;
        if (r < N_WOUTE) { const int e = r / IT_SQ; transpose_item<0>(F.in[I_EWOUT] + (size_t)e * DM * DM, DM, DM, (bf16_t*)WSP(WS_WOUTE + e * SZ_SQ), scr, r % IT_SQ, F.lane); continue; } r -= N_WOUTE;
        if (r < N_GLU) { const int e = r / IT_GLU; transpose_item<0>(F.in[I_GLUW] + (size_t)e * S5W * S5W, S5W, S5W, (bf16_t*)WSP(WS_GLU + e * SZ_GLU), scr, r % IT_GLU, F.lane); continue; } r -= N_GLU;
        if (r < N_WINO) { const int o = r / IT_WINO; transpose_item<0>(F.in[I_OWIN] + (size_t)o * DM * ODD_IN, DM, ODD_IN, (bf16_t*)WSP(WS_WINO + o * SZ_WINO), scr, r % IT_WINO, F.lane, F.in[I_MIXN] + (2 * o + 1) * DM); continue; } r -= N_WINO;
        if (r < N_WOUTO) { const int o = r / IT_SQ; transpose_item<0>(F.in[I_OWOUT] + (size_t)o * DM * DM, DM, DM, (bf16_t*)WSP(WS_WOUTO + o * SZ_SQ), scr, r % IT_SQ, F.lane); continue; } r -= N_WOUTO;
        if (r < N_KV) { const int l = r / IT_KV; transpose_item<0>(F.in[I_CWKV] + (size_t)l * DM * 2 * DM, DM, 2 * DM, (bf16_t*)POOLP(PL_WKVT) + (size_t)l * 2 * DM * DM, scr, r % IT_KV, F.lane); continue; } r -= N_KV;
        { const int l = r / IT_SQ; transpose_item<0>(F.in[I_CWO] + (size_t)l * DM * DM, DM, DM, (bf16_t*)POOLP(PL_WOT) + (size_t)l * DM * DM, scr, r % IT_SQ, F.lane); }
    }
    convert_rows(F.in[I_CWQ], (bf16_t*)POOLP(PL_WQB), (size_t)4 * DM * DM / 8, (size_t)F.bid * NTHREADS + F.tid, (size_t)F.G * NTHREADS);
    for (int m = gw; m < 4 * 2 * NMEM; m += NGW) { const int l = m / (2 * NMEM), s = (m / NMEM) & 1, j = m % NMEM;
        rms_row_to_bf16(F.in[s ? I_MS : I_MP] + (size_t)j * DM, F.in[I_MN] + l * DM, (bf16_t*)POOLP(PL_MEMN) + (size_t)m * DM, nullptr, F.lane); }
    for (int m = gw; m < TT; m += NGW) { const float* src = m < T_P ? F.in[I_XP] + (size_t)m * DM : F.in[I_XS] + (size_t)(m - T_P) * DM;
        const f32x4* xr = (const f32x4*)src + F.lane; f32x4* xo = (f32x4*)(F.x + (size_t)m * DM) + F.lane; u32x2* bo = (u32x2*)((bf16_t*)WSP(WS_HB) + (size_t)m * DM) + F.lane; float s = 0.f;
#pragma unroll
        for (int j = 0; j < 8; ++j) { const f32x4 v = xr[64 * j]; xo[64 * j] = v; u32x2 w; w.x = cvt_pk_bf16(v.x, v.y); w.y = cvt_pk_bf16(v.z, v.w); bo[64 * j] = w; s += (v.x * v.x + v.y * v.y) + (v.z * v.z + v.w * v.w); }
        s = wave_sum(s);
        if (F.lane < 8) ((float*)(WSP(WS_MISC) + MISC_PSS))[(size_t)m * 8 + F.lane] = F.lane == 0 ? s : 0.f; }
    { float* rope = (float*)(WSP(WS_MISC) + MISC_ROPE); const int gt = F.bid * NTHREADS + F.tid;
      if (gt < 256 * 32) { const int pos = gt >> 5, i = gt & 31; const float inv = powf(10000.0f, -(float)(2 * i) / 64.0f); float sn, cs; sincosf((float)pos * inv, &sn, &cs); rope[gt * 2] = cs; rope[gt * 2 + 1] = sn; }
      if (gt < 2) { float s1 = 0.f, s2 = 0.f; for (int q = 0; q < 64; ++q) { s1 += F.in[I_LQ1][gt * 64 + q] * F.in[I_LK1][gt * 64 + q]; s2 += F.in[I_LQ2][gt * 64 + q] * F.in[I_LK2][gt * 64 + q]; }
          const float linit = 0.8f - 0.6f * expf(-0.3f * (float)(2 * gt)); ((float*)(WSP(WS_MISC) + MISC_LAM))[gt * 2] = expf(s1) - expf(s2) + linit; ((float*)(WSP(WS_MISC) + MISC_LAM))[gt * 2 + 1] = linit; } }
    __syncthreads();
    for (int w = F.bid; w < 2 * S5G; w += F.G) s5_precompute_group(F, w / S5G, w % S5G);
}

#ifndef GQA_SDEPTH
#define GQA_SDEPTH 1
#endif
#ifndef DIFF_SDEPTH
#define DIFF_SDEPTH 1
#endif
namespace att {
constexpr int NW = 8, QBLK = 32, KVBLK = 64, DV = 128;
constexpr float THR = 8.f;
__device__ __forceinline__ int crow(int r, int hi) { return (r & 3) + 8 * (r >> 2) + 4 * hi; }
template <int DQK> __device__ __forceinline__ int kswz(int row, int colB) { if (DQK == 128) return row * 256 + (colB ^ ((row & 7) << 4)); else return row * 128 + (colB ^ (((row >> 1) & 7) << 4)); }
__device__ __forceinline__ int v_st(int k, int c) { const int kk = (k & ~0xC) | ((k & 4) << 1) | ((k & 8) >> 1); return ((kk >> 3) * 4 + (c >> 5)) * 512 + ((kk & 7) * 32 + (c & 31)) * 2; }
__device__ __forceinline__ int v_rd_base(int lane) { return ((lane & 3) << 3) | (((lane >> 2) & 3) << 6) | (((lane >> 4) & 1) << 5) | (((lane >> 5) & 1) << 8); }
constexpr int v_rd_off(int d0, int ks, int half) { return d0 * 512 + ks * 4096 + half * 2048; }
template <int OFF> __device__ __forceinline__ s16x4 tr_read(int vb) { s16x4 r; asm volatile("ds_read_b64_tr_b16 %0, %1 offset:%2" : "=&v"(r) : "v"(vb), "i"(OFF) : "memory"); return r; }
template <int D0> __device__ __forceinline__ void pv_one(f32x16& od, int vb, bf16x8 pa0, bf16x8 pa1, bf16x8 pa2, bf16x8 pa3) {
  const s16x4 l0 = tr_read<v_rd_off(D0, 0, 0)>(vb), h0 = tr_read<v_rd_off(D0, 0, 1)>(vb), l1 = tr_read<v_rd_off(D0, 1, 0)>(vb), h1 = tr_read<v_rd_off(D0, 1, 1)>(vb);
  const s16x4 l2 = tr_read<v_rd_off(D0, 2, 0)>(vb), h2 = tr_read<v_rd_off(D0, 2, 1)>(vb), l3 = tr_read<v_rd_off(D0, 3, 0)>(vb), h3 = tr_read<v_rd_off(D0, 3, 1)>(vb);
  asm volatile("s_waitcnt lgkmcnt(0)" ::: "memory"); SBAR();
#define PK(L, H) (bf16x8){L[0], L[1], L[2], L[3], H[0], H[1], H[2], H[3]}
  od = __builtin_amdgcn_mfma_f32_32x32x16_bf16(pa0, PK(l0, h0), od, 0, 0, 0);
  od = __builtin_amdgcn_mfma_f32_32x32x16_bf16(pa1, PK(l1, h1), od, 0, 0, 0);
  od = __builtin_amdgcn_mfma_f32_32x32x16_bf16(pa2, PK(l2, h2), od, 0, 0, 0);
  od = __builtin_amdgcn_mfma_f32_32x32x16_bf16(pa3, PK(l3, h3), od, 0, 0, 0);
#undef PK
}
__device__ __forceinline__ void pv_d0(f32x16* o, int vb, bf16x8 pa0, bf16x8 pa1, bf16x8 pa2, bf16x8 pa3) {
  pv_one<0>(o[0], vb, pa0, pa1, pa2, pa3); pv_one<1>(o[1], vb, pa0, pa1, pa2, pa3); pv_one<2>(o[2], vb, pa0, pa1, pa2, pa3); pv_one<3>(o[3], vb, pa0, pa1, pa2, pa3);
}
template <int DQK> struct Cst { static constexpr float SCALE = DQK == 128 ? 0.088388347648318440f : 0.125f; static constexpr float C = SCALE * 1.4426950408889634f; };

template <int DQK>
__device__ __forceinline__ void partialSM(f32x16& p0, f32x16& p1, float& m_reg, float& mn, float& alpha) {
  constexpr float C = Cst<DQK>::C, SCALE = Cst<DQK>::SCALE;
  float pmax = p0[0];
#pragma unroll
  for (int r = 1; r < 16; ++r) pmax = fmaxf(pmax, p0[r]);
#pragma unroll
  for (int r = 0; r < 16; ++r) pmax = fmaxf(pmax, p1[r]);
  { auto rr = __builtin_amdgcn_permlane32_swap(__float_as_uint(pmax), __float_as_uint(pmax), false, false);
    pmax = fmaxf(__uint_as_float(rr[0]), __uint_as_float(rr[1])); }
  if (__builtin_expect(__all(pmax - m_reg <= THR / SCALE), 1)) { mn = m_reg; alpha = 1.f; }
  else { mn = fmaxf(m_reg, pmax); alpha = __builtin_amdgcn_exp2f((m_reg - mn) * C); m_reg = mn; }
  const float mnC = -mn * C;
#pragma unroll
  for (int r = 0; r < 16; ++r) p0[r] = fmaf(p0[r], C, mnC);
#pragma unroll
  for (int r = 0; r < 16; ++r) p1[r] = fmaf(p1[r], C, mnC);
#pragma unroll
  for (int r = 0; r < 16; ++r) p0[r] = __builtin_amdgcn_exp2f(p0[r]);
}
__device__ __forceinline__ void finishSM(f32x16& p0, f32x16& p1, float alpha, float& l_reg, bf16x8& pa0, bf16x8& pa1, bf16x8& pa2, bf16x8& pa3) {
#pragma unroll
  for (int r = 0; r < 16; ++r) p1[r] = __builtin_amdgcn_exp2f(p1[r]);
  float ps = 0;
#pragma unroll
  for (int r = 0; r < 16; ++r) ps += p0[r];
#pragma unroll
  for (int r = 0; r < 16; ++r) ps += p1[r];
  { auto rr = __builtin_amdgcn_permlane32_swap(__float_as_uint(ps), __float_as_uint(ps), false, false);
    ps = __uint_as_float(rr[0]) + __uint_as_float(rr[1]); }
  l_reg = l_reg * alpha + ps;
#define PK4(P, BASE, OUT) do { unsigned a0 = cvt_pk_bf16(P[BASE + 0], P[BASE + 1]), a1 = cvt_pk_bf16(P[BASE + 2], P[BASE + 3]);   \
    unsigned b0 = cvt_pk_bf16(P[BASE + 4], P[BASE + 5]), b1 = cvt_pk_bf16(P[BASE + 6], P[BASE + 7]);                              \
    auto r0 = __builtin_amdgcn_permlane32_swap(a0, b0, false, false); auto r1 = __builtin_amdgcn_permlane32_swap(a1, b1, false, false); \
    u32x4 w = {r0[0], r1[0], r0[1], r1[1]}; OUT = *reinterpret_cast<bf16x8*>(&w); } while (0)
  PK4(p0, 0, pa0); PK4(p0, 8, pa1); PK4(p1, 0, pa2); PK4(p1, 8, pa3);
#undef PK4
}
template <int DQK, bool ALIBI>
__device__ __forceinline__ void qkt(f32x16& p0, f32x16& p1, const char* Ks, const bf16x8* qr, int r32, int hi, float dq, float sl) {
  if (ALIBI) {
    float dh = dq - (float)(4 * hi); asm volatile("" : "+v"(dh));
#pragma unroll
    for (int r = 0; r < 16; ++r) { const float c = (float)((r & 3) + 8 * (r >> 2)); p0[r] = -sl * fabsf(dh - c); p1[r] = -sl * fabsf(dh - (c + 32.f)); }
  } else { p0 = f32x16{}; p1 = f32x16{}; }
#pragma unroll
  for (int d0 = 0; d0 < DQK / 16; ++d0) { const int cb = (d0 * 16 + hi * 8) * 2;
    const bf16x8 b0 = *reinterpret_cast<const bf16x8*>(Ks + kswz<DQK>(r32, cb));
    const bf16x8 b1 = *reinterpret_cast<const bf16x8*>(Ks + kswz<DQK>(32 + r32, cb));
    p0 = __builtin_amdgcn_mfma_f32_32x32x16_bf16(b0, qr[d0], p0, 0, 0, 0);
    p1 = __builtin_amdgcn_mfma_f32_32x32x16_bf16(b1, qr[d0], p1, 0, 0, 0); }
}

template <int DQK, bool ALIBI, int SDEPTH>
__device__ __forceinline__ void attn_pass(const bf16_t* __restrict__ Qw, const bf16_t* __restrict__ Kh, const bf16_t* __restrict__ Vh, int seq, char* lds, f32x16 (&o)[4], float qpos, float sl, int tid) {
  constexpr int SHM_V = KVBLK * DV * 2, SHM_K = KVBLK * DQK * 2;
  const int wid = tid >> 6, lane = tid & 63, r32 = lane & 31, hi = lane >> 5;
  char* V_lds = lds; char* K_lds = lds + 2 * SHM_V;
  float* ws = (float*)(lds + 2 * SHM_V + 2 * SHM_K) + wid * 64; float* li_l = ws; float* al_l = ws + 32;
  float m_reg = -1e30f, l_reg = 0; bf16x8 qr[DQK / 16];
#pragma unroll
  for (int d0 = 0; d0 < 4; ++d0) o[d0] = f32x16{};
#pragma unroll
  for (int d0 = 0; d0 < DQK / 16; ++d0) qr[d0] = *reinterpret_cast<const bf16x8*>(Qw + d0 * 16);
  const int sr = tid >> 4, sc = (tid & 15) * 8, vst0 = v_st(sr, sc), vst1 = v_st(32 + sr, sc);
  const int kr = DQK == 128 ? sr : (tid >> 3), kc = DQK == 128 ? sc : (tid & 7) * 8;
  const int vb0 = (int)(uintptr_t)V_lds + v_rd_base(lane);
  struct { bf16x8 vs0, vs1, ks0, ks1; } sr_[SDEPTH];
#define SLOAD(i, k0) do { sr_[i].vs0 = *(const bf16x8*)(Vh + (size_t)((k0) + sr) * ZLD + sc); sr_[i].vs1 = *(const bf16x8*)(Vh + (size_t)((k0) + 32 + sr) * ZLD + sc); \
    sr_[i].ks0 = *(const bf16x8*)(Kh + (size_t)((k0) + kr) * ZLD + kc); if (DQK == 128) sr_[i].ks1 = *(const bf16x8*)(Kh + (size_t)((k0) + 32 + kr) * ZLD + kc); } while (0)
#define SWRITE(b, i) do { *(bf16x8*)(V_lds + (b) * SHM_V + vst0) = sr_[i].vs0; *(bf16x8*)(V_lds + (b) * SHM_V + vst1) = sr_[i].vs1; \
    *(bf16x8*)(K_lds + (b) * SHM_K + kswz<DQK>(kr, kc * 2)) = sr_[i].ks0; if (DQK == 128) *(bf16x8*)(K_lds + (b) * SHM_K + kswz<DQK>(32 + kr, kc * 2)) = sr_[i].ks1; } while (0)
#define SWAIT() do { if (SDEPTH == 1) asm volatile("s_waitcnt vmcnt(0)" ::: "memory"); else if (DQK == 128) asm volatile("s_waitcnt vmcnt(4)" ::: "memory"); else asm volatile("s_waitcnt vmcnt(3)" ::: "memory"); } while (0)
#define RESC(a) do { if (__any((a) < 1.f)) { if (hi == 0) al_l[r32] = (a); asm volatile("s_waitcnt lgkmcnt(0)" ::: "memory"); \
    _Pragma("unroll") for (int d = 0; d < 4; ++d) _Pragma("unroll") for (int r = 0; r < 16; ++r) o[d][r] *= al_l[crow(r, hi)]; } } while (0)
  f32x16 pA0, pA1, pB0, pB1; float mnA, mnB, alA, alB; bf16x8 pa0, pa1, pa2, pa3; const int NT = seq / KVBLK;
  constexpr int SE = 0, SO = SDEPTH - 1;
  SLOAD(SE, 0); asm volatile("s_waitcnt vmcnt(0)" ::: "memory"); SWRITE(0, SE); __syncthreads();
  qkt<DQK, ALIBI>(pA0, pA1, K_lds, qr, r32, hi, qpos, sl); partialSM<DQK>(pA0, pA1, m_reg, mnA, alA);
  SLOAD(SO, KVBLK); if (SDEPTH == 2) { if (2 < NT) SLOAD(SE, 2 * KVBLK); }
  SWAIT(); SWRITE(1, SO); __syncthreads();
  _Pragma("unroll 1") for (int j = 1; j + 1 < NT; j += 2) {
    SBAR(); qkt<DQK, ALIBI>(pB0, pB1, K_lds + SHM_K, qr, r32, hi, qpos - (float)(j * KVBLK), sl);
    finishSM(pA0, pA1, alA, l_reg, pa0, pa1, pa2, pa3); SBAR();
    SLOAD(SO, (j + SDEPTH) * KVBLK); SBAR();
    pv_d0(o, vb0, pa0, pa1, pa2, pa3); partialSM<DQK>(pB0, pB1, m_reg, mnB, alB);
    __syncthreads(); SWAIT(); SWRITE(0, SE);
    RESC(alB); __syncthreads();
    SBAR(); qkt<DQK, ALIBI>(pA0, pA1, K_lds, qr, r32, hi, qpos - (float)((j + 1) * KVBLK), sl);
    finishSM(pB0, pB1, alB, l_reg, pa0, pa1, pa2, pa3); SBAR();
    if (SDEPTH == 1 || j + 3 < NT) SLOAD(SE, (j + 1 + SDEPTH) * KVBLK); SBAR();
    pv_d0(o, vb0 + SHM_V, pa0, pa1, pa2, pa3); partialSM<DQK>(pA0, pA1, m_reg, mnA, alA);
    __syncthreads(); SWAIT(); SWRITE(1, SO);
    RESC(alA); __syncthreads();
  }
  SBAR(); qkt<DQK, ALIBI>(pB0, pB1, K_lds + SHM_K, qr, r32, hi, qpos - (float)((NT - 1) * KVBLK), sl);
  finishSM(pA0, pA1, alA, l_reg, pa0, pa1, pa2, pa3); SBAR();
  pv_d0(o, vb0, pa0, pa1, pa2, pa3); partialSM<DQK>(pB0, pB1, m_reg, mnB, alB);
  __syncthreads(); RESC(alB);
  finishSM(pB0, pB1, alB, l_reg, pa0, pa1, pa2, pa3); SBAR();
  pv_d0(o, vb0 + SHM_V, pa0, pa1, pa2, pa3);
  if (hi == 0) li_l[r32] = l_reg; asm volatile("s_waitcnt lgkmcnt(0)" ::: "memory");
#pragma unroll
  for (int r = 0; r < 16; ++r) { const float rl = __builtin_amdgcn_rcpf(li_l[crow(r, hi)]);
#pragma unroll
    for (int d0 = 0; d0 < 4; ++d0) o[d0][r] *= rl; }
#undef SLOAD
#undef SWRITE
#undef SWAIT
#undef RESC
}
}

__device__ __forceinline__ void gqa_attn_phase(const Frame& F) {
    const bf16_t* Z = (const bf16_t*)POOLP(PL_Z); bf16_t* CAT = (bf16_t*)POOLP(PL_CAT);
    constexpr int NU_S = 16 * (T_S / 256), NU = NU_S + 16 * (T_P / 256);
    for (int L = F.bid; L < NU; L += F.G) {
        int tid = threadIdx.x; asm volatile("" : "+v"(tid));
        const int lane = tid & 63, r32 = lane & 31, hi = lane >> 5, wid = tid >> 6;
        int seq, head, qb;
        if (L < NU_S) { const int x = L & 7, r = L >> 3, kvh = x & 3, half = x >> 2; seq = 1; head = kvh * 4 + (r & 3); qb = half * 32 + (r >> 2); }
        else { const int Lp = L - NU_S, x = Lp & 7, r = Lp >> 3, kvh = x & 3, half = x >> 2; seq = 0; head = kvh * 4 + (r & 3); qb = half * 16 + (r >> 2); }
        const int t0 = seq ? T_P : 0, slen = seq ? T_S : T_P, kvh = head >> 2;
        const bf16_t* Qw = Z + (size_t)(t0 + qb * 256 + wid * 32 + r32) * ZLD + head * 128 + hi * 8;
        const bf16_t* Kh = Z + (size_t)t0 * ZLD + 2048 + kvh * 128; const bf16_t* Vh = Z + (size_t)t0 * ZLD + 2560 + kvh * 128;
        f32x16 o[4];
        att::attn_pass<128, false, GQA_SDEPTH>(Qw, Kh, Vh, slen, F.ldsg, o, 0.f, 0.f, tid);
        bf16_t* Ow = CAT + (size_t)(t0 + qb * 256 + wid * 32) * DM + head * 128;
#pragma unroll
        for (int r = 0; r < 16; ++r) { const int orow = att::crow(r, hi);
#pragma unroll
            for (int d0 = 0; d0 < 4; ++d0) Ow[(size_t)orow * DM + d0 * 32 + r32] = f2bf(o[d0][r]); }
    }
}

__device__ __forceinline__ void qk_bound_pass(const Frame& F, int e) {
    const bf16_t* Z = (const bf16_t*)POOLP(PL_Z); unsigned* ctl = (unsigned*)WSP(WS_CTL) + CW_QKB + e * 64;
    const int gw = F.bid * NWAVES + F.wave, NGW = F.G * NWAVES, lane = F.lane;
    float mx[2][2] = {{0.f, 0.f}, {0.f, 0.f}};
    for (int t = gw; t < TT; t += NGW) {
        const bf16_t* row = Z + (size_t)t * ZLD + lane * 16;
#pragma unroll
        for (int qk = 0; qk < 2; ++qk) { const u32x4 a = *(const u32x4*)(row + qk * 1024), b = *(const u32x4*)(row + qk * 1024 + 8);
            float s = bflo(a.x) * bflo(a.x) + bfhi(a.x) * bfhi(a.x) + bflo(a.y) * bflo(a.y) + bfhi(a.y) * bfhi(a.y) + bflo(a.z) * bflo(a.z) + bfhi(a.z) * bfhi(a.z) + bflo(a.w) * bflo(a.w) + bfhi(a.w) * bfhi(a.w)
                    + bflo(b.x) * bflo(b.x) + bfhi(b.x) * bfhi(b.x) + bflo(b.y) * bflo(b.y) + bfhi(b.y) * bfhi(b.y) + bflo(b.z) * bflo(b.z) + bfhi(b.z) * bfhi(b.z) + bflo(b.w) * bflo(b.w) + bfhi(b.w) * bfhi(b.w);
            s += __shfl_xor(s, 1); s += __shfl_xor(s, 2);
            if (t < T_P) mx[0][qk] = fmaxf(mx[0][qk], s); else mx[1][qk] = fmaxf(mx[1][qk], s); }
    }
    LAS float* red = (LAS float*)F.lds;
    if ((lane & 3) == 0) {
#pragma unroll
        for (int sq = 0; sq < 2; ++sq)
#pragma unroll
            for (int qk = 0; qk < 2; ++qk) red[(F.wave * 4 + sq * 2 + qk) * 16 + (lane >> 2)] = mx[sq][qk]; }
    LDS_WAIT(); __syncthreads();
    if (F.tid < 64) { float m = 0.f;
#pragma unroll
        for (int w = 0; w < 8; ++w) m = fmaxf(m, red[w * 64 + F.tid]);
        atomicMax(ctl + F.tid, __float_as_uint(m)); }
    __syncthreads();
}

__device__ __forceinline__ void diff_attn_phase(const Frame& F, int e, int rep = 0) {
    const bf16_t* Z = (const bf16_t*)POOLP(PL_Z); bf16_t* CAT = (bf16_t*)POOLP(PL_CAT); float* ST = (float*)POOLP(PL_STASH);
    const float lam = ((const float*)(WSP(WS_MISC) + MISC_LAM))[e * 2], linit = ((const float*)(WSP(WS_MISC) + MISC_LAM))[e * 2 + 1];
    const float* sg = F.in[I_SUBLN] + e * 128;
    unsigned* ctl = (unsigned*)WSP(WS_CTL); const unsigned* qkb = ctl + CW_QKB + e * 64; unsigned* qctr = ctl + CW_QUEUE + e * 64 + rep * 256;
    constexpr int NU = 8 * (T_S / 256) + 8 * (T_P / 256);
    LAS int* uslot = (LAS int*)(F.lds + RING_BYTES + 64);
    for (;;) {
        __syncthreads();
        if (threadIdx.x == 0) *uslot = (int)__hip_atomic_fetch_add(qctr, 1u, RLX_AGENT);
        LDS_WAIT(); __syncthreads();
        const int u = __builtin_amdgcn_readfirstlane(*uslot);
        if (u >= NU) break;
        int tid = threadIdx.x; asm volatile("" : "+v"(tid));
        const int lane = tid & 63, r32 = lane & 31, hi = lane >> 5, wid = tid >> 6;
        f32x4* st = (f32x4*)ST + ((size_t)F.bid * NTHREADS + tid) * 16;
        const int head = 7 - u / 96, rr = u % 96, seq = rr < 64 ? 1 : 0, qb = seq ? rr : rr - 64;
        const int t0 = seq ? T_P : 0, slen = seq ? T_S : T_P;
        const float slope = exp2f(-(float)(head + 1)), sl = slope * 8.0f;
        const bf16_t* Vh = Z + (size_t)t0 * ZLD + 2048 + head * 128;
        f32x16 o[4];
        for (int m = 0; m < 2; ++m) {
            const float q2 = __uint_as_float(__hip_atomic_load(qkb + (seq * 2 + 0) * 16 + head * 2 + m, RLX_AGENT)), k2 = __uint_as_float(__hip_atomic_load(qkb + (seq * 2 + 1) * 16 + head * 2 + m, RLX_AGENT));
            const float Bnd = 0.25f * sqrtf(q2 * k2) + 32.0f;
            float Wf = Bnd / slope; if (!(Wf < (float)slen)) Wf = (float)slen;
            const int W = (int)Wf + 1;
            int tlo = (qb * 256 - W) >> 6; if (tlo < 0) tlo = 0;
            int thi = (qb * 256 + 256 + W + 63) >> 6; if (thi > slen / 64) thi = slen / 64;
            if ((thi - tlo) & 1) { if (thi < slen / 64) ++thi; else --tlo; }
            tlo = __builtin_amdgcn_readfirstlane(tlo); thi = __builtin_amdgcn_readfirstlane(thi);
            const float qpos = (float)(qb * 256 + wid * 32 + r32 - tlo * 64);
            const bf16_t* Qw = Z + (size_t)(t0 + qb * 256 + wid * 32 + r32) * ZLD + head * 128 + m * 64 + hi * 8;
            const bf16_t* Kh = Z + (size_t)(t0 + tlo * 64) * ZLD + 1024 + head * 128 + m * 64;
            att::attn_pass<64, true, DIFF_SDEPTH>(Qw, Kh, Vh + (size_t)(tlo * 64) * ZLD, (thi - tlo) * 64, F.ldsg, o, qpos, sl, tid);
            if (m == 0) {
#pragma unroll
                for (int d0 = 0; d0 < 4; ++d0)
#pragma unroll
                    for (int q = 0; q < 4; ++q) st[d0 * 4 + q] = (f32x4){o[d0][4 * q], o[d0][4 * q + 1], o[d0][4 * q + 2], o[d0][4 * q + 3]};
            }
        }
        float ss[16];
#pragma unroll
        for (int r = 0; r < 16; ++r) ss[r] = 0.f;
#pragma unroll
        for (int d0 = 0; d0 < 4; ++d0) {
#pragma unroll
            for (int q = 0; q < 4; ++q) { const f32x4 s4 = st[d0 * 4 + q];
#pragma unroll
                for (int i = 0; i < 4; ++i) { const int r = 4 * q + i; const float a = s4[i] - lam * o[d0][r]; o[d0][r] = a; ss[r] += a * a; } }
            asm volatile("" ::: "memory"); }
#pragma unroll
        for (int r = 0; r < 16; ++r) { float s = ss[r]; s += __shfl_xor(s, 1); s += __shfl_xor(s, 2); s += __shfl_xor(s, 4); s += __shfl_xor(s, 8); s += __shfl_xor(s, 16);
            ss[r] = (1.0f - linit) / sqrtf(s * (1.f / 128.f) + SUBLN_EPS); }
        bf16_t* Ow = CAT + (size_t)(t0 + qb * 256 + wid * 32) * DM + 1024 + head * 128;
#pragma unroll
        for (int d0 = 0; d0 < 4; ++d0) { const float gcol = sg[d0 * 32 + r32];
#pragma unroll
            for (int r = 0; r < 16; ++r) Ow[(size_t)att::crow(r, hi) * DM + d0 * 32 + r32] = f2bf(o[d0][r] * ss[r] * gcol); }
    }
}

constexpr int PH_BASE = 3, PH_PER = 16, PH_END = PH_BASE + 8 * PH_PER - 1;
__host__ __device__ inline bool phase_exists(int pid) {
    if (pid < PH_BASE) return true;
    const int hl = (pid - PH_BASE) / PH_PER, k = (pid - PH_BASE) % PH_PER, f = hl & 1, l = hl >> 1;
    if (k <= 1) return true;
    if (k == 14) return hl == 7;
    if (k == 15 || f == 1 || k == 2 || k == 10 || k == 12) return false;
    if ((l & 1) && (k == 6 || k == 7 || k == 8)) return false;
    return true;
}

__device__ __forceinline__ bool fresh_frame(Frame& F) { int t = threadIdx.x; asm volatile("" : "+v"(t)); F.tid = t; F.lane = t & 63; F.wave = __builtin_amdgcn_readfirstlane(t >> 6); return true; }
__global__ void __launch_bounds__(NTHREADS, 2) fwd_kernel(Args args) {
    extern __shared__ __attribute__((aligned(16))) unsigned char lds[];
    Frame F;
    F.lds = (LAS unsigned char*)lds; F.ldsg = (char*)lds;
    F.MISC = (volatile LAS unsigned*)(F.lds + MISC_OFF);
    F.tid = threadIdx.x; F.lane = F.tid & 63; F.wave = __builtin_amdgcn_readfirstlane(F.tid >> 6);
    F.G = gridDim.x; F.bid = blockIdx.x; F.in = args.in; F.x = args.out; F.ws = args.ws;
    for (int u = F.tid; u < (LDS_BYTES - RING_BYTES) / 4; u += NTHREADS) ((LAS unsigned*)(F.lds + RING_BYTES))[u] = 0u;
    __syncthreads();
    XcdBarrier bar = xcd_barrier_post((unsigned*)(F.ws + WS_CTL) + CW_BAR + args.li * XCD_BAR_WORDS, F.MISC + 8);
    const int lo = args.ph_lo, hi = args.ph_hi;
#define PH(p) (lo <= (p) && (p) < hi && fresh_frame(F))
#define ENDPH(p) do { if ((p) + 1 < hi) xcd_barrier(bar); } while (0)
    float* const PSS = (float*)(F.ws + WS_MISC + MISC_PSS);
    const int rep = args.pad;
#ifdef PROBE_K
#define RSCALE(s) (rep == 0 ? (s) : 0.0f)
#else
#define RSCALE(s) (s)
#endif

    if (PH(0)) { prologue_phase(F); ENDPH(0); }
    if (PH(1)) {
        auto S = make_sched(F, POOLP(PL_MEMN), DM, POOLP(PL_WKVT), DM, 256, 2 * DM, 8, ZKv{});
        EpiBf16<0> E{(bf16_t*)POOLP(PL_KVB), 2 * DM, (size_t)256 * 2 * DM, 0, 0, nullptr, nullptr, nullptr};
        pg8::gemm_phase(F.lds, DM, DM, DM, S, E, F.tid); ENDPH(1);
    }
    if (PH(2)) {
        { auto S = make_sched(F, POOLP(PL_KVB), 2 * DM, POOLP(PL_WQB), DM, 256, DM, 32, ZKf{});
          EpiBf16<2> E{(bf16_t*)WSP(WS_KF), DM, (size_t)256 * DM, 0, 0, F.in[I_CN], nullptr, nullptr};
          pg8::gemm_phase(F.lds, 2 * DM, DM, 512, S, E, F.tid); }
        { auto S = make_sched(F, POOLP(PL_WOT), DM, POOLP(PL_KVB), 2 * DM, DM, 256, 32, ZVw{});
          EpiBf16<0> E{(bf16_t*)WSP(WS_VWT), 1024, (size_t)DM * 1024, 256, 2, nullptr, nullptr, nullptr};
          pg8::gemm_phase(F.lds, DM, 2 * DM, 512, S, E, F.tid); }
        ENDPH(2);
    }
    for (int hl = 0; hl < 8; ++hl) {
        const int l = hl >> 1, f = hl & 1, pb = PH_BASE + hl * PH_PER, eo = l >> 1;
        const bool even = (l & 1) == 0;
        if (PH(pb + 0)) {
            auto S = make_sched(F, WSP(WS_HB), DM, WSP(WS_WGU + (size_t)hl * SZ_WGU), DM, TT, 2 * DFF, 1, ZNone{});
            EpiSwiglu E{F.ws, DFF, F.lds};
            pg8::gemm_phase(F.lds, DM, DM, DM, S, E, F.tid);
            ENDPH(pb + 0);
        }
        if (PH(pb + 1)) {
            auto S = make_sched(F, POOLP(PL_ACT), DFF, WSP(WS_WD + (size_t)hl * SZ_WD), DFF, TT, DM, 1, ZNone{});
            { EpiResidNorm E{F.x, RSCALE(0.5f), F.ws, (LAS float*)(F.lds + EXCH_OFF)}; pg8::gemm_phase(F.lds, DFF, DFF, DFF, S, E, F.tid); }
            ENDPH(pb + 1);
        }
        if (f == 0) {
            if (even) {
                if (PH(pb + 3)) {
                    auto S = make_sched(F, WSP(WS_HB), DM, WSP(WS_WINE + (size_t)eo * SZ_WINE), DM, TT, EVEN_IN, 1, ZNone{});
                    EpiWinEven E{F.ws, F.lds};
                    pg8::gemm_phase(F.lds, DM, DM, DM, S, E, F.tid);
                    ENDPH(pb + 3);
                }
                if (PH(pb + 4)) {
                    auto S = make_sched(F, POOLP(PL_UX), S5K2, WSP(WS_WST + (size_t)eo * 64 * SZ_WST), S5K1, NCH, S5NS, S5G, ZLin{(size_t)NCH * S5K2 * 2, SZ_WST});
                    EpiF32 E{(float*)POOLP(PL_SST), S5G * S5NS, (size_t)S5NS};
                    pg8::gemm_phase(F.lds, S5K2, S5K1, S5K1, S, E, F.tid);
                    qk_bound_pass(F, eo); ENDPH(pb + 4);
                }
                if (PH(pb + 5)) { s5_scan_phase(F, eo); ENDPH(pb + 5); }
                if (PH(pb + 6)) {
                    auto S = make_sched(F, POOLP(PL_UX), S5K2, WSP(WS_TG + (size_t)eo * 64 * SZ_TG), S5K2, NCH, S5K1, S5G, ZLin{(size_t)NCH * S5K2 * 2, SZ_TG});
                    EpiS5Out E{(bf16_t*)POOLP(PL_GB)};
                    pg8::gemm_phase(F.lds, S5K2, S5K2, S5K2, S, E, F.tid); ENDPH(pb + 6);
                }
                if (PH(pb + 7)) {
                    auto S = make_sched(F, POOLP(PL_GB), S5W, WSP(WS_GLU + (size_t)eo * SZ_GLU), S5W, TT, S5W, 1, ZNone{});
                    EpiGlu E{(const bf16_t*)POOLP(PL_GB), F.in[I_GLUB] + eo * S5W, (bf16_t*)POOLP(PL_CAT)};
                    pg8::gemm_phase(F.lds, S5W, S5W, S5W, S, E, F.tid); ENDPH(pb + 7);
                }
                if (PH(pb + 8)) { diff_attn_phase(F, eo, rep); ENDPH(pb + 8); }
            } else {
                if (PH(pb + 3)) {
                    auto S = make_sched(F, WSP(WS_HB), DM, WSP(WS_WINO + (size_t)eo * SZ_WINO), DM, TT, ODD_IN, 1, ZNone{});
                    EpiBf16<1> E{(bf16_t*)POOLP(PL_Z), ZLD, 0, 0, 0, nullptr, F.ws, F.lds};
                    pg8::gemm_phase(F.lds, DM, DM, DM, S, E, F.tid); ENDPH(pb + 3);
                }
                if (PH(pb + 4)) { qk_prep_phase(F, eo); ENDPH(pb + 4); }
                if (PH(pb + 5)) { gqa_attn_phase(F); ENDPH(pb + 5); }
            }
            if (PH(pb + 9)) {
                auto S = make_sched(F, POOLP(PL_CAT), DM, even ? WSP(WS_WOUTE + (size_t)eo * SZ_SQ) : WSP(WS_WOUTO + (size_t)eo * SZ_SQ), DM, TT, DM, 1, ZNone{});
                { EpiResidNorm E{F.x, RSCALE(1.0f), F.ws, (LAS float*)(F.lds + EXCH_OFF)}; pg8::gemm_phase(F.lds, DM, DM, DM, S, E, F.tid); }
                ENDPH(pb + 9);
            }
            if (PH(pb + 11)) {
                auto S = make_sched(F, WSP(WS_HB), DM, WSP(WS_KF + (size_t)l * 2 * SZ_KF), DM, TT, 1024, 1, ZNone{}); S.split = T_P / 256; S.bseq = SZ_KF;
                EpiCrossSm E{F.ws, (LAS f32x2*)(F.lds + EXCH_OFF), F.lds};
                pg8::gemm_phase(F.lds, DM, DM, DM, S, E, F.tid);
                ENDPH(pb + 11);
            }
            if (PH(pb + 13)) {
                auto S = make_sched(F, POOLP(PL_CP), 1024, WSP(WS_VWT + (size_t)l * 2 * SZ_KF), 1024, TT, DM, 1, ZNone{}); S.split = T_P / 256; S.bseq = SZ_KF;
                EpiResidNorm E{F.x, RSCALE(1.0f), F.ws, (LAS float*)(F.lds + EXCH_OFF)};
                pg8::gemm_phase(F.lds, 1024, 1024, 1024, S, E, F.tid); ENDPH(pb + 13);
            }
        }
        if (hl == 7 && PH(pb + 14)) { final_norm_phase(F, F.in[I_FINN]); ENDPH(pb + 14); }
    }
#undef PH
#undef ENDPH
}

#ifndef MK_PER_PHASE
#define MK_PER_PHASE 0
#endif
extern "C" void kernel_launch(void* const* d_in, const int* in_sizes, int n_in, void* d_out, int out_size, void* d_ws, size_t ws_size, hipStream_t stream) {
    static int grid = 0;
    if (grid == 0) {
        if (n_in != N_IN || out_size != TT * DM || ws_size < WS_END) { fprintf(stderr, "kernel_launch: unexpected shapes: n_in %d out %d ws %zu (need %zu)\n", n_in, out_size, ws_size, (size_t)WS_END); grid = -1; return; }
        int dev = 0, cus = 0, per_cu = 0;
        if (hipGetDevice(&dev) != hipSuccess || hipDeviceGetAttribute(&cus, hipDeviceAttributeMultiprocessorCount, dev) != hipSuccess) { grid = -1; return; }
        if (hipFuncSetAttribute((const void*)fwd_kernel, hipFuncAttributeMaxDynamicSharedMemorySize, LDS_BYTES) != hipSuccess) { fprintf(stderr, "kernel_launch: hipFuncSetAttribute failed\n"); grid = -1; return; }
        if (hipOccupancyMaxActiveBlocksPerMultiprocessor(&per_cu, (const void*)fwd_kernel, NTHREADS, LDS_BYTES) != hipSuccess || per_cu < 1) { fprintf(stderr, "kernel_launch: occupancy query says %d\n", per_cu); (void)hipGetLastError(); grid = -1; return; }
        grid = cus;
    }
    if (grid < 0) return;
    (void)hipMemsetAsync((char*)d_ws + WS_CTL, 0, CTL_BYTES, stream);
    Args a{};
    for (int i = 0; i < N_IN; ++i) a.in[i] = (const float*)d_in[i];
    a.out = (float*)d_out; a.ws = (unsigned char*)d_ws; a.pad = 0;
#if MK_PER_PHASE
    int li = 0;
    for (int p = 0; p < PH_END; ++p) { if (!phase_exists(p)) continue; a.ph_lo = p; a.ph_hi = p + 1; a.li = li++; a.pad = 0;
        hipLaunchKernelGGL(fwd_kernel, dim3(grid), dim3(NTHREADS), LDS_BYTES, stream, a);
#ifdef PROBE_K
        { const int kind = p < PH_BASE ? 100 + p : (p - PH_BASE) % PH_PER;
          if (kind == PROBE_K) for (int r = 1; r <= PROBE_REPS; ++r) { a.pad = r; hipLaunchKernelGGL(fwd_kernel, dim3(grid), dim3(NTHREADS), LDS_BYTES, stream, a); } }
#endif
    }
#else
    a.ph_lo = 0; a.ph_hi = PH_END; a.li = 0;
    hipLaunchKernelGGL(fwd_kernel, dim3(grid), dim3(NTHREADS), LDS_BYTES, stream, a);
#endif
    const hipError_t le = hipPeekAtLastError();
    if (le != hipSuccess) fprintf(stderr, "kernel_launch: launch failed: %s\n", hipGetErrorName(le));
}
```

Before: 23.35 ms.

## Store residual as bf16 plus 8-bit correction and parallelize S5 scan

The fp32 residual stream is replaced by a split encoding: the existing bf16 copy plus an 8-bit low-order correction kept in a tile-ordered side buffer. Residual-update epilogues and the final norm decode and re-encode from these. This cuts residual read/write traffic roughly in half, at the cost of reduced residual precision. The S5 scan is also changed to a chunked two-pass scan with a block-level carry combine, for more parallelism per sequence. Smaller additions are an optional setprio macro (off by default), a reversed tile-order flag, and a templated KV stride.

```diff
diff --git a/kernel.hip b/kernel.hip
--- a/kernel.hip
+++ b/kernel.hip
@@ -107,14 +107,14 @@
 
 struct Unit { int pm, pn, z; };
 struct Enum {
-    int nM, nN, nZ, nwg, G, c;
-    __device__ __forceinline__ void init(int nM_, int nN_, int nZ_, int G_, int c_) { nM = nM_; nN = nN_; nZ = nZ_; nwg = nM * nN * nZ; G = G_; c = c_; }
+    int nM, nN, nZ, nwg, G, c, rev;
+    __device__ __forceinline__ void init(int nM_, int nN_, int nZ_, int G_, int c_) { nM = nM_; nN = nN_; nZ = nZ_; nwg = nM * nN * nZ; G = G_; c = c_; rev = 0; }
     __device__ __forceinline__ bool next(int i, Unit& u) const {
         const long L = (long)i * G + c; if (L >= nwg) return false;
         int wgid = (int)L; { const int q = nwg / NXCD, r = nwg % NXCD, xcd = wgid % NXCD, off = wgid / NXCD; wgid = (xcd < r ? xcd * (q + 1) : r * (q + 1) + (xcd - r) * q) + off; }
         const int per = nM * nN; u.z = wgid / per; wgid -= u.z * per;
         const int nig = WGM * nN, gid = wgid / nig, fm = gid * WGM, gsz = (nM - fm) < WGM ? (nM - fm) : WGM;
-        u.pm = fm + ((wgid % nig) % gsz); u.pn = (wgid % nig) / gsz; return true;
+        u.pm = fm + ((wgid % nig) % gsz); u.pn = (wgid % nig) / gsz; if (rev) u.pm = nM - 1 - u.pm; return true;
     }
 };
 
@@ -249,6 +249,7 @@
 constexpr size_t PL_ACT = 0;
 constexpr size_t PL_Z = 0;
 constexpr size_t PL_UX = 144 * MiB;
+constexpr size_t PL_KC = 144 * MiB;
 constexpr size_t PL_SST = 216 * MiB;
 constexpr size_t PL_GB = 264 * MiB;
 constexpr size_t PL_CAT = 312 * MiB;
@@ -261,7 +262,8 @@
 constexpr size_t PL_MEMN = 128 * MiB;
 constexpr size_t PL_KVB = 136 * MiB;
 constexpr size_t POOL_BYTES = 440 * MiB;
-constexpr size_t WS_END = WS_POOL + POOL_BYTES;
+constexpr size_t WS_X = WS_POOL + POOL_BYTES;
+constexpr size_t WS_END = WS_X + (size_t)TT * DM;
 
 constexpr int CW_BAR = 4096;
 constexpr int CW_DBG = 1024;
@@ -300,6 +302,22 @@
 }
 
 typedef f32x4 Acc[2][2][4][2];
+__device__ __forceinline__ float res_dec(unsigned hb  , float lob  ) {
+    const int e = (int)((hb >> 7) & 0xFFu); const float sd = __uint_as_float((unsigned)(e > 15 ? e - 15 : 0) << 23);
+    return fmaf(lob - 128.0f, sd, __uint_as_float(hb << 16));
+}
+__device__ __forceinline__ float res_enc_lo(float x, unsigned hb) {
+    const int e = (int)((hb >> 7) & 0xFFu); const float se = e > 15 ? __uint_as_float((unsigned)(269 - e) << 23) : 0.f;
+    return fminf(__builtin_rintf(fmaf(x - __uint_as_float(hb << 16), se, 128.0f)), 255.0f);
+}
+__device__ __forceinline__ unsigned pack4_u8(float a, float b, float c, float dd) { return (unsigned)a | ((unsigned)b << 8) | ((unsigned)c << 16) | ((unsigned)dd << 24); }
+__device__ __forceinline__ void res_enc4(const f32x4 v, unsigned& w0, unsigned& w1, unsigned& lo) {
+    w0 = cvt_pk_bf16(v[0], v[1]); w1 = cvt_pk_bf16(v[2], v[3]);
+    lo = pack4_u8(res_enc_lo(v[0], w0 & 0xFFFFu), res_enc_lo(v[1], w0 >> 16), res_enc_lo(v[2], w1 & 0xFFFFu), res_enc_lo(v[3], w1 >> 16));
+}
+__device__ __forceinline__ f32x4 res_dec4(unsigned w0, unsigned w1, unsigned lo) {
+    return (f32x4){res_dec(w0 & 0xFFFFu, (float)(lo & 0xFFu)), res_dec(w0 >> 16, (float)((lo >> 8) & 0xFFu)), res_dec(w1 & 0xFFFFu, (float)((lo >> 16) & 0xFFu)), res_dec(w1 >> 16, (float)(lo >> 24))};
+}
 __device__ __forceinline__ unsigned char* fresh_ws(unsigned char* ws) { asm volatile("" : "+s"(ws)); return ws; }
 __device__ __forceinline__ void pss_prefetch(LAS unsigned char* lds, const unsigned char* ws, int pm, int par, int wid, int lane) {
     const unsigned char* src = ws + WS_MISC + MISC_PSS + (size_t)pm * 8192 + wid * 1024 + lane * 16;
@@ -335,33 +353,28 @@
                 *(u32x4*)(O + (size_t)(row0 + ai * 128 + m * 16) * ldc + col0) = w; }
     }
 };
-struct EpiResidNorm { static constexpr bool PERM = false, PREFETCH = false; float* X; float scale; unsigned char* ws; LAS float* red;
+struct EpiResidNorm { static constexpr bool PERM = true, PREFETCH = false; float scale; unsigned char* ws; LAS float* red;
     __device__ __forceinline__ void operator()(Acc& acc, const pg8::Unit& u, int wr, int wc, int fr, int fq, int par) const {
-        const int row0 = u.pm * 256 + wr * 64 + fr, col0 = u.pn * 256 + wc * 32 + 4 * fq;
+        const int row0 = u.pm * 256 + wr * 64 + fr, col0 = u.pn * 256 + wc * 32 + 8 * fq, tid = (wr * 4 + wc) * 64 + fq * 16 + fr;
         unsigned char* w_ = fresh_ws(ws); bf16_t* XB = (bf16_t*)(w_ + WS_HB); float* PSS = (float*)(w_ + WS_MISC + MISC_PSS);
+        u32x4* XL = (u32x4*)(w_ + WS_X + (size_t)(u.pm * 8 + u.pn) * 65536) + tid;
 #pragma unroll
         for (int ai = 0; ai < 2; ++ai) {
-            f32x4 xv[4][2][2];
-#pragma unroll
-            for (int m = 0; m < 4; ++m) { const float* rp = X + (size_t)(row0 + ai * 128 + m * 16) * DM + col0;
-#pragma unroll
-                for (int bj = 0; bj < 2; ++bj)
-#pragma unroll
-                    for (int n = 0; n < 2; ++n) xv[m][bj][n] = *(const f32x4*)(rp + bj * 128 + n * 16); }
-#pragma unroll
-            for (int m = 0; m < 4; ++m) { const size_t ro = (size_t)(row0 + ai * 128 + m * 16) * DM + col0; float* rp = X + ro; bf16_t* bp = XB + ro; float s = 0.f;
-#pragma unroll
-                for (int bj = 0; bj < 2; ++bj)
-#pragma unroll
-                    for (int n = 0; n < 2; ++n) { const f32x4 v = xv[m][bj][n] + acc[ai][bj][m][n] * scale; *(f32x4*)(rp + bj * 128 + n * 16) = v;
-                        u32x2 w; w.x = cvt_pk_bf16(v[0], v[1]); w.y = cvt_pk_bf16(v[2], v[3]); *(u32x2*)(bp + bj * 128 + n * 16) = w;
-                        s += (v[0] * v[0] + v[1] * v[1]) + (v[2] * v[2] + v[3] * v[3]); }
+            u32x4 hv[4][2], lv[4];
+#pragma unroll
+            for (int m = 0; m < 4; ++m) { const bf16_t* bp = XB + (size_t)(row0 + ai * 128 + m * 16) * DM + col0; hv[m][0] = *(const u32x4*)bp; hv[m][1] = *(const u32x4*)(bp + 128); lv[m] = XL[(ai * 4 + m) * 512]; }
+#pragma unroll
+            for (int m = 0; m < 4; ++m) { bf16_t* bp = XB + (size_t)(row0 + ai * 128 + m * 16) * DM + col0; float s = 0.f; u32x4 lo;
+#pragma unroll
+                for (int bj = 0; bj < 2; ++bj) { const f32x4 v0 = res_dec4(hv[m][bj].x, hv[m][bj].y, lv[m][bj * 2]) + acc[ai][bj][m][0] * scale, v1 = res_dec4(hv[m][bj].z, hv[m][bj].w, lv[m][bj * 2 + 1]) + acc[ai][bj][m][1] * scale;
+                    unsigned a0, a1, a2, a3, l0, l1; res_enc4(v0, a0, a1, l0); res_enc4(v1, a2, a3, l1); *(u32x4*)(bp + bj * 128) = (u32x4){a0, a1, a2, a3}; lo[bj * 2] = l0; lo[bj * 2 + 1] = l1;
+                    s += ((v0[0] * v0[0] + v0[1] * v0[1]) + (v0[2] * v0[2] + v0[3] * v0[3])) + ((v1[0] * v1[0] + v1[1] * v1[1]) + (v1[2] * v1[2] + v1[3] * v1[3])); }
+                XL[(ai * 4 + m) * 512] = lo;
                 s += __shfl_xor(s, 16); s += __shfl_xor(s, 32);
                 if (fq == 0) red[(ai * 128 + wr * 64 + m * 16 + fr) * 4 + wc] = s; }
             asm volatile("" ::: "memory"); }
         asm volatile("s_waitcnt lgkmcnt(0)" ::: "memory"); __builtin_amdgcn_s_barrier(); asm volatile("" ::: "memory");
-        const int t = (wr * 4 + wc) * 64 + fq * 16 + fr;
-        if (t < 256) { const f32x4 r4 = *(const LAS f32x4*)(red + t * 4); PSS[(size_t)(u.pm * 256 + t) * 8 + u.pn] = (r4.x + r4.y) + (r4.z + r4.w); }
+        if (tid < 256) { const f32x4 r4 = *(const LAS f32x4*)(red + tid * 4); PSS[(size_t)(u.pm * 256 + tid) * 8 + u.pn] = (r4.x + r4.y) + (r4.z + r4.w); }
     }
 };
 template <int MODE> struct EpiBf16 { static constexpr bool PERM = true, PREFETCH = (MODE == 1); bf16_t* O; int ldc; size_t zhi, zlo; int zshift; const float* aux; unsigned char* ws; LAS unsigned char* lds;
@@ -533,14 +546,21 @@
     for (int m = gw; m < TT; m += NGW) rms_row_to_bf16(F.x + (size_t)m * DM, g, HB + (size_t)m * DM, nullptr, F.lane);
 }
 __device__ __forceinline__ void final_norm_phase(const Frame& F, const float* g) {
-    const int gw = F.bid * NWAVES + F.wave, NGW = F.G * NWAVES;
-    for (int m = gw; m < TT; m += NGW) {
-        f32x4* xr = (f32x4*)(F.x + (size_t)m * DM) + F.lane; f32x4 v[8]; float s = 0.f;
-#pragma unroll
-        for (int j = 0; j < 8; ++j) { v[j] = xr[64 * j]; s += (v[j].x * v[j].x + v[j].y * v[j].y) + (v[j].z * v[j].z + v[j].w * v[j].w); }
-        const float rstd = 1.0f / sqrtf(wave_sum(s) * (1.f / DM) + EPS); const f32x4* gr = (const f32x4*)g + F.lane;
-#pragma unroll
-        for (int j = 0; j < 8; ++j) { const f32x4 gg = gr[64 * j]; xr[64 * j] = v[j] * rstd * gg; }
+    const float* PSS = (const float*)(WSP(WS_MISC) + MISC_PSS); const bf16_t* XB = (const bf16_t*)WSP(WS_HB);
+    const int tid = F.tid, wid = tid >> 6, wr = wid >> 2, wc = wid & 3, fq = (tid >> 4) & 3, fr = tid & 15;
+    for (int L = F.bid; L < (TT / 256) * 8; L += F.G) { const int pm = L >> 3, pn = L & 7;
+        const u32x4* XL = (const u32x4*)(WSP(WS_X) + (size_t)L * 65536) + tid; const int row0 = pm * 256 + wr * 64 + fr, col0 = pn * 256 + wc * 32 + 8 * fq;
+        float rs[2][4]; row_rstd(PSS, row0, rs);
+        f32x4 gg[2][2];
+#pragma unroll
+        for (int bj = 0; bj < 2; ++bj) { gg[bj][0] = *(const f32x4*)(g + col0 + bj * 128); gg[bj][1] = *(const f32x4*)(g + col0 + bj * 128 + 4); }
+#pragma unroll
+        for (int ai = 0; ai < 2; ++ai)
+#pragma unroll
+            for (int m = 0; m < 4; ++m) { const size_t ro = (size_t)(row0 + ai * 128 + m * 16) * DM + col0; const u32x4 lo = XL[(ai * 4 + m) * 512];
+#pragma unroll
+                for (int bj = 0; bj < 2; ++bj) { const u32x4 h = *(const u32x4*)(XB + ro + bj * 128); float* op = F.x + ro + bj * 128;
+                    *(f32x4*)op = res_dec4(h.x, h.y, lo[bj * 2]) * rs[ai][m] * gg[bj][0]; *(f32x4*)(op + 4) = res_dec4(h.z, h.w, lo[bj * 2 + 1]) * rs[ai][m] * gg[bj][1]; } }
     }
 }
 
@@ -592,27 +612,48 @@
 }
 
 __device__ __forceinline__ void s5_scan_phase(const Frame& F, int e) {
-    const int gt = F.bid * NTHREADS + F.tid;
-    if (gt >= 2 * 2 * 64 * 64) return;
-    const int p = gt & 63, g = (gt >> 6) & 63, dir = (gt >> 12) & 1, seq = gt >> 13;
     const float* SST = (const float*)POOLP(PL_SST); bf16_t* UX = (bf16_t*)POOLP(PL_UX);
-    const f32x2 aL = ((const f32x2*)(WSP(WS_MISC) + MISC_AL))[((e * 2 + dir) * 64 + g) * 64 + p];
-    const int c0 = seq ? NCH_P : 0, c1 = seq ? NCH : NCH_P, n = c1 - c0;
-    float xr = 0.f, xi = 0.f;
-    const int step = dir == 0 ? 1 : -1; int c = dir == 0 ? c0 : c1 - 1;
-    for (int it = 0; it < n; it += 8) {
-        f32x2 s[8];
-#pragma unroll
-        for (int q = 0; q < 8; ++q) s[q] = *(const f32x2*)(SST + ((size_t)(c + q * step) * 64 + g) * 256 + dir * 128 + 2 * p);
-#pragma unroll
-        for (int q = 0; q < 8; ++q) { *(unsigned*)(UX + ((size_t)g * NCH + (c + q * step)) * S5K2 + S5K1 + dir * 128 + 2 * p) = cvt_pk_bf16(xr, xi);
-            const float nr = aL.x * xr - aL.y * xi + s[q].x, ni = aL.x * xi + aL.y * xr + s[q].y; xr = nr; xi = ni; }
-        c += 8 * step;
+    LAS f32x2* tot = (LAS f32x2*)F.lds;
+    const int p = F.lane, w = F.wave;
+    for (int item = F.bid; item < 2 * 2 * 64; item += F.G) {
+        const int g = item & 63, dir = (item >> 6) & 1, seq = item >> 7;
+        const f32x2 aL = ((const f32x2*)(WSP(WS_MISC) + MISC_AL))[((e * 2 + dir) * 64 + g) * 64 + p];
+        const int c0 = seq ? NCH_P : 0, cs = seq ? 32 : 16;
+        const int step = dir == 0 ? 1 : -1;
+        const float* sbase = SST + (size_t)g * 256 + dir * 128 + 2 * p;
+        bf16_t* xbase = UX + (size_t)g * NCH * S5K2 + S5K1 + dir * 128 + 2 * p;
+#pragma unroll 1
+        for (int q = 0; q < 2; ++q) { const int s = 2 * w + q; int c = c0 + s * cs + (dir == 0 ? 0 : cs - 1); float xr = 0.f, xi = 0.f;
+#pragma unroll 1
+            for (int it = 0; it < cs; it += 8) { f32x2 sv[8];
+#pragma unroll
+                for (int k = 0; k < 8; ++k) sv[k] = *(const f32x2*)(sbase + (size_t)(c + k * step) * (64 * 256));
+#pragma unroll
+                for (int k = 0; k < 8; ++k) { const float nr = aL.x * xr - aL.y * xi + sv[k].x, ni = aL.x * xi + aL.y * xr + sv[k].y; xr = nr; xi = ni; }
+                c += 8 * step; }
+            tot[s * 64 + p] = (f32x2){xr, xi}; }
+        LDS_WAIT(); __syncthreads();
+        float pr = aL.x, pi = aL.y;
+        for (int k = cs; k > 1; k >>= 1) { const float nr = pr * pr - pi * pi, ni = 2.f * pr * pi; pr = nr; pi = ni; }
+#pragma unroll 1
+        for (int q = 0; q < 2; ++q) { const int s = 2 * w + q; float xr = 0.f, xi = 0.f;
+            if (dir == 0) { for (int j = 0; j < s; ++j) { const f32x2 t = tot[j * 64 + p]; const float nr = pr * xr - pi * xi + t.x, ni = pr * xi + pi * xr + t.y; xr = nr; xi = ni; } }
+            else { for (int j = 15; j > s; --j) { const f32x2 t = tot[j * 64 + p]; const float nr = pr * xr - pi * xi + t.x, ni = pr * xi + pi * xr + t.y; xr = nr; xi = ni; } }
+            int c = c0 + s * cs + (dir == 0 ? 0 : cs - 1);
+#pragma unroll 1
+            for (int it = 0; it < cs; it += 8) { f32x2 sv[8];
+#pragma unroll
+                for (int k = 0; k < 8; ++k) sv[k] = *(const f32x2*)(sbase + (size_t)(c + k * step) * (64 * 256));
+#pragma unroll
+                for (int k = 0; k < 8; ++k) { *(unsigned*)(xbase + (size_t)(c + k * step) * S5K2) = cvt_pk_bf16(xr, xi);
+                    const float nr = aL.x * xr - aL.y * xi + sv[k].x, ni = aL.x * xi + aL.y * xr + sv[k].y; xr = nr; xi = ni; }
+                c += 8 * step; } }
+        __syncthreads();
     }
 }
 
 __device__ __forceinline__ void qk_prep_phase(const Frame& F, int o) {
-    bf16_t* Z = (bf16_t*)POOLP(PL_Z); const float* rope = (const float*)(WSP(WS_MISC) + MISC_ROPE);
+    bf16_t* Z = (bf16_t*)POOLP(PL_Z); bf16_t* KC = (bf16_t*)POOLP(PL_KC); const float* rope = (const float*)(WSP(WS_MISC) + MISC_ROPE);
     const float* qg = F.in[I_QN] + o * 128, *kg = F.in[I_KN] + o * 128;
     const int sub = F.lane >> 4, j = F.lane & 15;
     const long nrows = (long)TT * 20, gq = ((long)F.bid * NWAVES + F.wave) * 4 + sub, nq = (long)F.G * NWAVES * 4;
@@ -627,11 +668,11 @@
         const float rstd = 1.0f / sqrtf(s * (1.f / 128.f) + EPS); const float* gg = (hh < 16 ? qg : kg) + j * 8;
         const int tl = t < T_P ? t : t - T_P; const int pos = (j < 8) ? (tl >> 6) : (tl & 63);
         const float* rp = rope + ((size_t)pos * 32 + 8 * (j & 3)) * 2;
-        float o[8];
+        float ov[8];
 #pragma unroll
         for (int q = 0; q < 8; ++q) { const float x = v[q] * rstd * gg[q]; const float y = __shfl_xor(x, 4); const float cs = rp[2 * q], sn = rp[2 * q + 1];
-            o[q] = (j & 4) ? (x * cs + y * sn) : (x * cs - y * sn); }
-        u32x4 ow; ow.x = cvt_pk_bf16(o[0], o[1]); ow.y = cvt_pk_bf16(o[2], o[3]); ow.z = cvt_pk_bf16(o[4], o[5]); ow.w = cvt_pk_bf16(o[6], o[7]);
+            ov[q] = (j & 4) ? (x * cs + y * sn) : (x * cs - y * sn); }
+        u32x4 ow; ow.x = cvt_pk_bf16(ov[0], ov[1]); ow.y = cvt_pk_bf16(ov[2], ov[3]); ow.z = cvt_pk_bf16(ov[4], ov[5]); ow.w = cvt_pk_bf16(ov[6], ov[7]);
         *(u32x4*)p = ow;
     }
 }
@@ -675,9 +716,11 @@
     for (int m = gw; m < 4 * 2 * NMEM; m += NGW) { const int l = m / (2 * NMEM), s = (m / NMEM) & 1, j = m % NMEM;
         rms_row_to_bf16(F.in[s ? I_MS : I_MP] + (size_t)j * DM, F.in[I_MN] + l * DM, (bf16_t*)POOLP(PL_MEMN) + (size_t)m * DM, nullptr, F.lane); }
     for (int m = gw; m < TT; m += NGW) { const float* src = m < T_P ? F.in[I_XP] + (size_t)m * DM : F.in[I_XS] + (size_t)(m - T_P) * DM;
-        const f32x4* xr = (const f32x4*)src + F.lane; f32x4* xo = (f32x4*)(F.x + (size_t)m * DM) + F.lane; u32x2* bo = (u32x2*)((bf16_t*)WSP(WS_HB) + (size_t)m * DM) + F.lane; float s = 0.f;
-#pragma unroll
-        for (int j = 0; j < 8; ++j) { const f32x4 v = xr[64 * j]; xo[64 * j] = v; u32x2 w; w.x = cvt_pk_bf16(v.x, v.y); w.y = cvt_pk_bf16(v.z, v.w); bo[64 * j] = w; s += (v.x * v.x + v.y * v.y) + (v.z * v.z + v.w * v.w); }
+        const f32x4* xr = (const f32x4*)src + F.lane; u32x2* bo = (u32x2*)((bf16_t*)WSP(WS_HB) + (size_t)m * DM) + F.lane; float s = 0.f;
+        const int rr = m & 255, ai = rr >> 7, wr = (rr >> 6) & 1, mm = (rr >> 4) & 3, fr = rr & 15, cc = 4 * F.lane, bj = cc >> 7, wc = (cc >> 5) & 3, fq = (cc >> 3) & 3, n = (cc >> 2) & 1;
+        unsigned* xl = (unsigned*)(WSP(WS_X) + (size_t)(m >> 8) * 8 * 65536) + ((size_t)((ai * 4 + mm) * 512 + (wr * 4 + wc) * 64 + fq * 16 + fr)) * 4 + bj * 2 + n;
+#pragma unroll
+        for (int j = 0; j < 8; ++j) { const f32x4 v = xr[64 * j]; unsigned a0, a1, lo; res_enc4(v, a0, a1, lo); bo[64 * j] = (u32x2){a0, a1}; xl[(size_t)j * 16384] = lo; s += (v.x * v.x + v.y * v.y) + (v.z * v.z + v.w * v.w); }
         s = wave_sum(s);
         if (F.lane < 8) ((float*)(WSP(WS_MISC) + MISC_PSS))[(size_t)m * 8 + F.lane] = F.lane == 0 ? s : 0.f; }
     { float* rope = (float*)(WSP(WS_MISC) + MISC_ROPE); const int gt = F.bid * NTHREADS + F.tid;
@@ -693,6 +736,14 @@
 #endif
 #ifndef DIFF_SDEPTH
 #define DIFF_SDEPTH 1
+#endif
+#ifndef ATT_SETPRIO
+#define ATT_SETPRIO 0
+#endif
+#if ATT_SETPRIO
+#define ATT_PRIO(x) __builtin_amdgcn_s_setprio(x)
+#else
+#define ATT_PRIO(x) do {} while (0)
 #endif
 namespace att {
 constexpr int NW = 8, QBLK = 32, KVBLK = 64, DV = 128;
@@ -708,10 +759,12 @@
   const s16x4 l2 = tr_read<v_rd_off(D0, 2, 0)>(vb), h2 = tr_read<v_rd_off(D0, 2, 1)>(vb), l3 = tr_read<v_rd_off(D0, 3, 0)>(vb), h3 = tr_read<v_rd_off(D0, 3, 1)>(vb);
   asm volatile("s_waitcnt lgkmcnt(0)" ::: "memory"); SBAR();
 #define PK(L, H) (bf16x8){L[0], L[1], L[2], L[3], H[0], H[1], H[2], H[3]}
+  ATT_PRIO(1);
   od = __builtin_amdgcn_mfma_f32_32x32x16_bf16(pa0, PK(l0, h0), od, 0, 0, 0);
   od = __builtin_amdgcn_mfma_f32_32x32x16_bf16(pa1, PK(l1, h1), od, 0, 0, 0);
   od = __builtin_amdgcn_mfma_f32_32x32x16_bf16(pa2, PK(l2, h2), od, 0, 0, 0);
   od = __builtin_amdgcn_mfma_f32_32x32x16_bf16(pa3, PK(l3, h3), od, 0, 0, 0);
+  ATT_PRIO(0);
 #undef PK
 }
 __device__ __forceinline__ void pv_d0(f32x16* o, int vb, bf16x8 pa0, bf16x8 pa1, bf16x8 pa2, bf16x8 pa3) {
@@ -764,15 +817,17 @@
 #pragma unroll
     for (int r = 0; r < 16; ++r) { const float c = (float)((r & 3) + 8 * (r >> 2)); p0[r] = -sl * fabsf(dh - c); p1[r] = -sl * fabsf(dh - (c + 32.f)); }
   } else { p0 = f32x16{}; p1 = f32x16{}; }
+  ATT_PRIO(1);
 #pragma unroll
   for (int d0 = 0; d0 < DQK / 16; ++d0) { const int cb = (d0 * 16 + hi * 8) * 2;
     const bf16x8 b0 = *reinterpret_cast<const bf16x8*>(Ks + kswz<DQK>(r32, cb));
     const bf16x8 b1 = *reinterpret_cast<const bf16x8*>(Ks + kswz<DQK>(32 + r32, cb));
     p0 = __builtin_amdgcn_mfma_f32_32x32x16_bf16(b0, qr[d0], p0, 0, 0, 0);
     p1 = __builtin_amdgcn_mfma_f32_32x32x16_bf16(b1, qr[d0], p1, 0, 0, 0); }
-}
-
-template <int DQK, bool ALIBI, int SDEPTH>
+  ATT_PRIO(0);
+}
+
+template <int DQK, bool ALIBI, int SDEPTH, int LDKV>
 __device__ __forceinline__ void attn_pass(const bf16_t* __restrict__ Qw, const bf16_t* __restrict__ Kh, const bf16_t* __restrict__ Vh, int seq, char* lds, f32x16 (&o)[4], float qpos, float sl, int tid) {
   constexpr int SHM_V = KVBLK * DV * 2, SHM_K = KVBLK * DQK * 2;
   const int wid = tid >> 6, lane = tid & 63, r32 = lane & 31, hi = lane >> 5;
@@ -787,8 +842,8 @@
   const int kr = DQK == 128 ? sr : (tid >> 3), kc = DQK == 128 ? sc : (tid & 7) * 8;
   const int vb0 = (int)(uintptr_t)V_lds + v_rd_base(lane);
   struct { bf16x8 vs0, vs1, ks0, ks1; } sr_[SDEPTH];
-#define SLOAD(i, k0) do { sr_[i].vs0 = *(const bf16x8*)(Vh + (size_t)((k0) + sr) * ZLD + sc); sr_[i].vs1 = *(const bf16x8*)(Vh + (size_t)((k0) + 32 + sr) * ZLD + sc); \
-    sr_[i].ks0 = *(const bf16x8*)(Kh + (size_t)((k0) + kr) * ZLD + kc); if (DQK == 128) sr_[i].ks1 = *(const bf16x8*)(Kh + (size_t)((k0) + 32 + kr) * ZLD + kc); } while (0)
+#define SLOAD(i, k0) do { sr_[i].vs0 = *(const bf16x8*)(Vh + (size_t)((k0) + sr) * LDKV + sc); sr_[i].vs1 = *(const bf16x8*)(Vh + (size_t)((k0) + 32 + sr) * LDKV + sc); \
+    sr_[i].ks0 = *(const bf16x8*)(Kh + (size_t)((k0) + kr) * LDKV + kc); if (DQK == 128) sr_[i].ks1 = *(const bf16x8*)(Kh + (size_t)((k0) + 32 + kr) * LDKV + kc); } while (0)
 #define SWRITE(b, i) do { *(bf16x8*)(V_lds + (b) * SHM_V + vst0) = sr_[i].vs0; *(bf16x8*)(V_lds + (b) * SHM_V + vst1) = sr_[i].vs1; \
     *(bf16x8*)(K_lds + (b) * SHM_K + kswz<DQK>(kr, kc * 2)) = sr_[i].ks0; if (DQK == 128) *(bf16x8*)(K_lds + (b) * SHM_K + kswz<DQK>(32 + kr, kc * 2)) = sr_[i].ks1; } while (0)
 #define SWAIT() do { if (SDEPTH == 1) asm volatile("s_waitcnt vmcnt(0)" ::: "memory"); else if (DQK == 128) asm volatile("s_waitcnt vmcnt(4)" ::: "memory"); else asm volatile("s_waitcnt vmcnt(3)" ::: "memory"); } while (0)
@@ -845,7 +900,7 @@
         const bf16_t* Qw = Z + (size_t)(t0 + qb * 256 + wid * 32 + r32) * ZLD + head * 128 + hi * 8;
         const bf16_t* Kh = Z + (size_t)t0 * ZLD + 2048 + kvh * 128; const bf16_t* Vh = Z + (size_t)t0 * ZLD + 2560 + kvh * 128;
         f32x16 o[4];
-        att::attn_pass<128, false, GQA_SDEPTH>(Qw, Kh, Vh, slen, F.ldsg, o, 0.f, 0.f, tid);
+        att::attn_pass<128, false, GQA_SDEPTH, ZLD>(Qw, Kh, Vh, slen, F.ldsg, o, 0.f, 0.f, tid);
         bf16_t* Ow = CAT + (size_t)(t0 + qb * 256 + wid * 32) * DM + head * 128;
 #pragma unroll
         for (int r = 0; r < 16; ++r) { const int orow = att::crow(r, hi);
@@ -914,7 +969,7 @@
             const float qpos = (float)(qb * 256 + wid * 32 + r32 - tlo * 64);
             const bf16_t* Qw = Z + (size_t)(t0 + qb * 256 + wid * 32 + r32) * ZLD + head * 128 + m * 64 + hi * 8;
             const bf16_t* Kh = Z + (size_t)(t0 + tlo * 64) * ZLD + 1024 + head * 128 + m * 64;
-            att::attn_pass<64, true, DIFF_SDEPTH>(Qw, Kh, Vh + (size_t)(tlo * 64) * ZLD, (thi - tlo) * 64, F.ldsg, o, qpos, sl, tid);
+            att::attn_pass<64, true, DIFF_SDEPTH, ZLD>(Qw, Kh, Vh + (size_t)(tlo * 64) * ZLD, (thi - tlo) * 64, F.ldsg, o, qpos, sl, tid);
             if (m == 0) {
 #pragma unroll
                 for (int d0 = 0; d0 < 4; ++d0)
@@ -1002,7 +1057,7 @@
         }
         if (PH(pb + 1)) {
             auto S = make_sched(F, POOLP(PL_ACT), DFF, WSP(WS_WD + (size_t)hl * SZ_WD), DFF, TT, DM, 1, ZNone{});
-            { EpiResidNorm E{F.x, RSCALE(0.5f), F.ws, (LAS float*)(F.lds + EXCH_OFF)}; pg8::gemm_phase(F.lds, DFF, DFF, DFF, S, E, F.tid); }
+            { EpiResidNorm E{RSCALE(0.5f), F.ws, (LAS float*)(F.lds + EXCH_OFF)}; pg8::gemm_phase(F.lds, DFF, DFF, DFF, S, E, F.tid); }
             ENDPH(pb + 1);
         }
         if (f == 0) {
@@ -1042,7 +1097,7 @@
             }
             if (PH(pb + 9)) {
                 auto S = make_sched(F, POOLP(PL_CAT), DM, even ? WSP(WS_WOUTE + (size_t)eo * SZ_SQ) : WSP(WS_WOUTO + (size_t)eo * SZ_SQ), DM, TT, DM, 1, ZNone{});
-                { EpiResidNorm E{F.x, RSCALE(1.0f), F.ws, (LAS float*)(F.lds + EXCH_OFF)}; pg8::gemm_phase(F.lds, DM, DM, DM, S, E, F.tid); }
+                { EpiResidNorm E{RSCALE(1.0f), F.ws, (LAS float*)(F.lds + EXCH_OFF)}; pg8::gemm_phase(F.lds, DM, DM, DM, S, E, F.tid); }
                 ENDPH(pb + 9);
             }
             if (PH(pb + 11)) {
@@ -1053,7 +1108,7 @@
             }
             if (PH(pb + 13)) {
                 auto S = make_sched(F, POOLP(PL_CP), 1024, WSP(WS_VWT + (size_t)l * 2 * SZ_KF), 1024, TT, DM, 1, ZNone{}); S.split = T_P / 256; S.bseq = SZ_KF;
-                EpiResidNorm E{F.x, RSCALE(1.0f), F.ws, (LAS float*)(F.lds + EXCH_OFF)};
+                EpiResidNorm E{RSCALE(1.0f), F.ws, (LAS float*)(F.lds + EXCH_OFF)};
                 pg8::gemm_phase(F.lds, 1024, 1024, 1024, S, E, F.tid); ENDPH(pb + 13);
             }
         }
```

Result: faster. 22.73 ms (-2.7%).
